# Kernel optimization log

Measured on AMD Instinct MI355X. Metric: run time of the kernel, lower is better.

## Reference

```python
"""Two-layer chunk-causal hybrid encoder trunk.

Layer 0 (even): RMSNorm -> one combined input projection whose columns are split between
  mixer A (RWKV-7 time mixing, 8 heads x 64) and mixer B (chunked attention with clipped
  relative-position bias, 8 heads x 64, own chunk + 8 previous chunks). Each branch carries
  a SiLU gate path of its own width. Gated outputs are concatenated -> one output projection
  -> residual add.
Layer 1 (odd): RMSNorm -> one combined input projection -> mixer C (gMLP spatial gating over
  groups of 128 positions, 8 channel groups with their own block-lower-triangular 128x128
  position-mixing matrices) times a SiLU gate path -> output projection -> residual add.
Final RMSNorm.

Input  x: (BATCH, SEQ, D_MODEL) float32.
Output  : (BATCH, SEQ, D_MODEL).
"""
import jax, jax.numpy as jnp
from jax import lax
import numpy as np

D_MODEL = 1024
BATCH = 16
SEQ = 2048
DEPTH = 2

CHUNK = 64
RW_HEAD_DIM = 64
RW_WIDTH = D_MODEL // 2
RW_HEADS = RW_WIDTH // RW_HEAD_DIM
DECAY_LORA = 64
AAA_LORA = 64
AT_HEAD_DIM = 64
AT_WIDTH = D_MODEL // 2
AT_HEADS = AT_WIDTH // AT_HEAD_DIM
LEFT_CHUNKS = 8
BAND_CHUNKS = LEFT_CHUNKS + 1
REL_CLIP = 2 * CHUNK
SG_CHUNK = 128
SG_WIDTH = D_MODEL
SG_GROUPS = 8
SG_GROUP_DIM = SG_WIDTH // SG_GROUPS
SHIFT_WIDTH = 3 * RW_WIDTH + DECAY_LORA + AAA_LORA
EVEN_IN = SHIFT_WIDTH + RW_WIDTH + 4 * AT_WIDTH
EVEN_MIX = RW_WIDTH + AT_WIDTH
ODD_IN = 3 * SG_WIDTH
RMS_EPS = 1e-6
LN_EPS = 1e-5
GN_EPS = 64e-5
NEG_INF = -1e30


def rmsnorm(x, g):
    x32 = x.astype(jnp.float32)
    y = x32 * lax.rsqrt(jnp.mean(x32 * x32, axis=-1, keepdims=True) + RMS_EPS)
    return (y * g.astype(jnp.float32)).astype(x.dtype)


def token_shift(p, mu):
    p_prev = jnp.pad(p, ((0, 0), (1, 0), (0, 0)))[:, :-1]
    return p + (p_prev - p) * mu


def rwkv7_mix(p_r, p_k, p_v, p_wd, p_ad, w0, w2, a0, a2, k_k, k_a, r_k, lnx_g, lnx_b):
    B, S, W = p_r.shape
    H, N = RW_HEADS, RW_HEAD_DIM
    f32 = jnp.float32
    r = p_r.astype(f32)
    k = p_k.astype(f32)
    v = p_v.astype(f32)
    w = -jax.nn.softplus(-(w0.astype(f32) + jnp.tanh(p_wd.astype(f32)) @ w2.astype(f32))) - 0.5
    decay = jnp.exp(-jnp.exp(w))
    a = jax.nn.sigmoid(a0.astype(f32) + p_ad.astype(f32) @ a2.astype(f32))
    heads = lambda t: t.reshape(B, S, H, N)
    kk = heads(k * k_k.astype(f32))
    kk = kk / jnp.maximum(jnp.sqrt(jnp.sum(kk * kk, axis=-1, keepdims=True)), 1e-12)
    k = k * (1.0 + (a - 1.0) * k_a.astype(f32))
    r_h, k_h, v_h, a_h = heads(r), heads(k), heads(v), heads(a)
    tm = lambda t: jnp.moveaxis(t, 1, 0)

    def step(state, inp):
        r_t, w_t, k_t, v_t, a_t, b_t = inp
        sa = jnp.einsum('bhvk,bhk->bhv', state, a_t)
        state = (state * w_t[:, :, None, :]
                 + sa[..., None] * b_t[:, :, None, :]
                 + v_t[..., None] * k_t[:, :, None, :])
        y_t = jnp.einsum('bhvk,bhk->bhv', state, r_t)
        return state, y_t

    s0 = jnp.zeros((B, H, N, N), f32)
    _, y = lax.scan(step, s0, (tm(r_h), tm(heads(decay)), tm(k_h), tm(v_h), tm(-kk), tm(kk * a_h)))
    y = jnp.moveaxis(y, 0, 1)
    mu = jnp.mean(y, axis=-1, keepdims=True)
    var = jnp.mean(jnp.square(y - mu), axis=-1, keepdims=True)
    y = ((y - mu) * lax.rsqrt(var + GN_EPS)).reshape(B, S, W)
    y = y * lnx_g.astype(f32) + lnx_b.astype(f32)
    bonus = jnp.sum(r_h * k_h * r_k.astype(f32), axis=-1, keepdims=True) * v_h
    y = y + bonus.reshape(B, S, W)
    return y.astype(p_r.dtype)


def chunk_attention(q, k, v, bias_table):
    B, S, W = q.shape
    H, Dh, L = AT_HEADS, AT_HEAD_DIM, CHUNK
    NC = S // L
    to_chunks = lambda t: t.reshape(B, NC, L, H, Dh).transpose(0, 3, 1, 2, 4)
    pad = ((0, 0), (0, 0), (LEFT_CHUNKS, 0), (0, 0), (0, 0))
    qc = to_chunks(q)
    kp = jnp.pad(to_chunks(k), pad)
    vp = jnp.pad(to_chunks(v), pad)
    qi = jnp.arange(L)
    kj = jnp.arange(BAND_CHUNKS * L)
    rel = LEFT_CHUNKS * L + qi[:, None] - kj[None, :]
    idx = jnp.clip(rel, -REL_CLIP, REL_CLIP) + REL_CLIP
    bias = bias_table[:, idx].astype(jnp.float32)
    scale = 1.0 / np.sqrt(Dh)

    def one_chunk(args):
        q_blk, c = args
        kb = lax.dynamic_slice_in_dim(kp, c, BAND_CHUNKS, axis=2).reshape(B, H, BAND_CHUNKS * L, Dh)
        vb = lax.dynamic_slice_in_dim(vp, c, BAND_CHUNKS, axis=2).reshape(B, H, BAND_CHUNKS * L, Dh)
        s = jnp.einsum('bhqd,bhkd->bhqk', q_blk, kb).astype(jnp.float32) * scale + bias
        valid = kj >= (LEFT_CHUNKS - c) * L
        s = jnp.where(valid[None, None, None, :], s, NEG_INF)
        p = jax.nn.softmax(s, axis=-1)
        return jnp.einsum('bhqk,bhkd->bhqd', p.astype(vb.dtype), vb)

    out = lax.map(one_chunk, (jnp.moveaxis(qc, 2, 0), jnp.arange(NC)))
    return out.transpose(1, 0, 3, 2, 4).reshape(B, S, W)


def spatial_gating(u, v, ln_g, ln_b, sg_w, sg_b):
    B, S, W = u.shape
    NB = S // SG_CHUNK
    v32 = v.astype(jnp.float32)
    mu = jnp.mean(v32, axis=-1, keepdims=True)
    var = jnp.mean(jnp.square(v32 - mu), axis=-1, keepdims=True)
    v = ((v32 - mu) * lax.rsqrt(var + LN_EPS) * ln_g.astype(jnp.float32)
         + ln_b.astype(jnp.float32)).astype(u.dtype)
    pos = jnp.arange(SG_CHUNK)
    mask = (pos[None, :] // CHUNK) <= (pos[:, None] // CHUNK)
    w = sg_w * mask[None].astype(sg_w.dtype)
    vb = v.reshape(B, NB, SG_CHUNK, SG_GROUPS, SG_GROUP_DIM)
    sv = jnp.einsum('gij,bnjgc->bnigc', w, vb) + sg_b.T[None, None, :, :, None]
    return u * sv.reshape(B, S, W)


def even_layer(h, g, w_in, shift_mu, w0, w2, a0, a2, k_k, k_a, r_k, lnx_g, lnx_b, att_bias, w_out):
    p = rmsnorm(h, g) @ w_in
    p_shift = token_shift(p[..., :SHIFT_WIDTH], shift_mu)
    p_r, p_k, p_v, p_wd, p_ad = jnp.split(
        p_shift, [RW_WIDTH, 2 * RW_WIDTH, 3 * RW_WIDTH, 3 * RW_WIDTH + DECAY_LORA], axis=-1)
    rest = p[..., SHIFT_WIDTH:]
    gate_a, q_b, k_b, v_b, gate_b = jnp.split(
        rest, [RW_WIDTH, RW_WIDTH + AT_WIDTH, RW_WIDTH + 2 * AT_WIDTH, RW_WIDTH + 3 * AT_WIDTH], axis=-1)
    y_a = rwkv7_mix(p_r, p_k, p_v, p_wd, p_ad, w0, w2, a0, a2, k_k, k_a, r_k, lnx_g, lnx_b)
    y_a = y_a * jax.nn.silu(gate_a)
    y_b = chunk_attention(q_b, k_b, v_b, att_bias) * jax.nn.silu(gate_b)
    return h + jnp.concatenate([y_a, y_b], axis=-1) @ w_out


def odd_layer(h, g, w_in, ln_g, ln_b, sg_w, sg_b, w_out):
    p = rmsnorm(h, g) @ w_in
    u, v, gate = jnp.split(p, [SG_WIDTH, 2 * SG_WIDTH], axis=-1)
    y = spatial_gating(jax.nn.gelu(u), jax.nn.gelu(v), ln_g, ln_b, sg_w, sg_b)
    return h + (y * jax.nn.silu(gate)) @ w_out


def setup_inputs(seed: int = 0) -> dict:
    key = jax.random.key(seed)
    ks = jax.random.split(key, 24)
    ne = (DEPTH + 1) // 2
    no = DEPTH // 2
    nrm = lambda k, shape, s: jax.random.normal(k, shape, jnp.float32) * s
    return {
        "x": nrm(ks[0], (BATCH, SEQ, D_MODEL), 1.0),
        "norm_g": 1.0 + nrm(ks[1], (DEPTH, D_MODEL), 0.01),
        "w_in_e": nrm(ks[2], (ne, D_MODEL, EVEN_IN), D_MODEL ** -0.5),
        "shift_mu": jax.random.uniform(ks[3], (ne, SHIFT_WIDTH), jnp.float32),
        "rw_w0": jax.random.uniform(ks[4], (ne, RW_WIDTH), jnp.float32, -4.0, 1.0),
        "rw_w2": nrm(ks[5], (ne, DECAY_LORA, RW_WIDTH), 0.5 * DECAY_LORA ** -0.5),
        "rw_a0": nrm(ks[6], (ne, RW_WIDTH), 0.1),
        "rw_a2": nrm(ks[7], (ne, AAA_LORA, RW_WIDTH), 0.5 * AAA_LORA ** -0.5),
        "rw_kk": 0.85 + nrm(ks[8], (ne, RW_WIDTH), 0.02),
        "rw_ka": 1.0 + nrm(ks[9], (ne, RW_WIDTH), 0.02),
        "rw_rk": nrm(ks[10], (ne, RW_HEADS, RW_HEAD_DIM), 0.1),
        "rw_lnx_g": 1.0 + nrm(ks[11], (ne, RW_WIDTH), 0.01),
        "rw_lnx_b": nrm(ks[12], (ne, RW_WIDTH), 0.01),
        "att_bias": nrm(ks[13], (ne, AT_HEADS, 2 * REL_CLIP + 1), 0.1),
        "w_out_e": nrm(ks[14], (ne, EVEN_MIX, D_MODEL), 0.5 * EVEN_MIX ** -0.5),
        "w_in_o": nrm(ks[15], (no, D_MODEL, ODD_IN), D_MODEL ** -0.5),
        "sg_ln_g": 1.0 + nrm(ks[16], (no, SG_WIDTH), 0.01),
        "sg_ln_b": nrm(ks[17], (no, SG_WIDTH), 0.01),
        "sg_w": nrm(ks[18], (no, SG_GROUPS, SG_CHUNK, SG_CHUNK), SG_CHUNK ** -0.5),
        "sg_b": 1.0 + nrm(ks[19], (no, SG_GROUPS, SG_CHUNK), 0.01),
        "w_out_o": nrm(ks[20], (no, SG_WIDTH, D_MODEL), 0.5 * SG_WIDTH ** -0.5),
        "final_g": 1.0 + nrm(ks[21], (D_MODEL,), 0.01),
    }


def reference(x, norm_g, w_in_e, shift_mu, rw_w0, rw_w2, rw_a0, rw_a2, rw_kk, rw_ka, rw_rk,
              rw_lnx_g, rw_lnx_b, att_bias, w_out_e, w_in_o, sg_ln_g, sg_ln_b, sg_w, sg_b,
              w_out_o, final_g):
    h = x
    for layer in range(DEPTH):
        i = layer // 2
        if layer % 2 == 0:
            h = even_layer(h, norm_g[layer], w_in_e[i], shift_mu[i], rw_w0[i], rw_w2[i], rw_a0[i],
                           rw_a2[i], rw_kk[i], rw_ka[i], rw_rk[i], rw_lnx_g[i], rw_lnx_b[i],
                           att_bias[i], w_out_e[i])
        else:
            h = odd_layer(h, norm_g[layer], w_in_o[i], sg_ln_g[i], sg_ln_b[i], sg_w[i], sg_b[i],
                          w_out_o[i])
    return rmsnorm(h, final_g)
```

## Files before the change

kernel.hip:

```cpp
#if defined(__HIP_DEVICE_COMPILE__)
#pragma clang attribute push(__attribute__((target("no-packed-fp32-ops"))), apply_to = function)
#endif
#include <hip/hip_runtime.h>
#include <hip/hip_cooperative_groups.h>
#include <cstdio>
#include <cstdint>
namespace cg = cooperative_groups;
#ifndef USE_PG8
#define USE_PG8 1
#endif
#ifndef N_LAUNCH_MODE
#define N_LAUNCH_MODE 1
#endif
#ifndef PHMASK
#define PHMASK 0x1ff
#endif
#ifndef USE_NAIVE_MIX
#define USE_NAIVE_MIX 0
#endif
#ifndef PROBE
#define PROBE 0
#endif
#ifndef USE_XBAR
#define USE_XBAR 1
#endif
namespace pg8 {
#define PG8_LAS __attribute__((address_space(3)))
typedef unsigned short bf16_t;
typedef short bf16x8 __attribute__((ext_vector_type(8)));
typedef float f32x4 __attribute__((ext_vector_type(4)));
typedef unsigned u32x4 __attribute__((ext_vector_type(4)));
constexpr int BM = 256, BK = 64, HALF = 128, HTB = HALF * BK * 2  , STAGE_BYTES = 8 * HTB, NXCD = 8, WGM = 8;

__host__ __device__ __forceinline__ int lds_byte(int r, int c) { const int st = (r >> 4) * 2 + (c >> 5), rr = r & 15, cc = c & 31, ob = rr * 64 + cc * 2; return st * 1024 + (ob ^ (((ob >> 9) & 1) << 5)); }
__host__ __device__ __forceinline__ void stage_rc(int b, int& R, int& C) { const int st = b / 1024, sb = b % 1024, swz = sb ^ (((sb >> 9) & 1) << 5); R = (st >> 1) * 16 + swz / 64; C = (st & 1) * 32 + (swz % 64) / 2; }
__host__ __device__ __forceinline__ int perm32(int rho) { const int n = rho >> 4, i = rho & 15; return 8 * (i >> 2) + 4 * n + (i & 3); }

struct Unit { int pm, pn; };
struct Gemm { const bf16_t* A; const bf16_t* Bt; int M, N, K; };

struct StaticOrder {
    int nM, nN, nwg, G, c;
    __host__ __device__ void init(int M, int N, int G_, int c_) { nM = M / BM; nN = N / BM; nwg = nM * nN; G = G_; c = c_; }
    __host__ __device__ bool next(int i, Unit& u) const {
        const long L = (long)i * G + c; if (L >= nwg) return false;
        int wgid = (int)L; { const int q = nwg / NXCD, r = nwg % NXCD, xcd = wgid % NXCD, off = wgid / NXCD; wgid = (xcd < r ? xcd * (q + 1) : r * (q + 1) + (xcd - r) * q) + off; }
        const int nig = WGM * nN, gid = wgid / nig, fm = gid * WGM, gsz = (nM - fm) < WGM ? (nM - fm) : WGM;
        u.pm = fm + ((wgid % nig) % gsz); u.pn = (wgid % nig) / gsz; return true;
    }
    __device__ __forceinline__ void a_ready(const Unit&) const {}
    __device__ __forceinline__ void done(const Unit&) const {}
};

__device__ __forceinline__ unsigned cvt_pk_bf16(float lo, float hi) { unsigned r; asm volatile("v_cvt_pk_bf16_f32 %0, %1, %2" : "=v"(r) : "v"(lo), "v"(hi)); return r; }
typedef float f32x2 __attribute__((ext_vector_type(2)));
__device__ __forceinline__ f32x2 gelu_pk(f32x2 v) {
    const f32x2 av = __builtin_elementwise_abs(v), d = av * 0.2316418882f + 1.0f;
    f32x2 t; t.x = __builtin_amdgcn_rcpf(d.x); t.y = __builtin_amdgcn_rcpf(d.y);
    f32x2 q = t * 0.5307027145f + (-0.7265760135f); q = q * t + 0.7107068705f; q = q * t + (-0.142248368f); q = q * t + 0.127414796f; q = q * t;
    const f32x2 s = (v * v) * (-0.72134752044f);
    f32x2 e; e.x = __builtin_amdgcn_exp2f(s.x); e.y = __builtin_amdgcn_exp2f(s.y);
    const f32x2 m = v * (q * e), r = v - m;
    f32x2 o; o.x = v.x < 0.f ? m.x : r.x; o.y = v.y < 0.f ? m.y : r.y; return o;
}

template <int ACT  > struct EpiBf16 {
    static constexpr bool PERM = true, AFTER_DRAIN = false; static_assert(ACT == 0 || ACT == 1, "EpiBf16: ACT is 0 (none) or 1 (gelu_pk)");
    bf16_t* O; int ldc; const float* bias; int split_cols; size_t split_stride; float scale0;
    __device__ __forceinline__ void operator()(const f32x4 (&acc)[2][2][4][2], const Unit& u, int wr, int wc, int fr, int fq) const {
        const int row0 = u.pm * BM + wr * 64 + fr; int colt = u.pn * BM; bf16_t* base = O;
        float sc = 1.f; if (split_cols) { const int t = colt / split_cols; base += (size_t)t * split_stride; colt -= t * split_cols; if (t == 0) sc = scale0; }
        const int col0 = colt + wc * 32 + 8 * fq, bcol0 = u.pn * BM + wc * 32 + 8 * fq;
        f32x4 bv[2][2];
#pragma unroll
        for (int bj = 0; bj < 2; ++bj)
#pragma unroll
            for (int n = 0; n < 2; ++n) bv[bj][n] = bias ? *(const f32x4*)(bias + bcol0 + bj * HALF + 4 * n) : (f32x4){0.f, 0.f, 0.f, 0.f};
#pragma unroll
        for (int ai = 0; ai < 2; ++ai)
#pragma unroll
            for (int m = 0; m < 4; ++m) { bf16_t* rowp = base + (size_t)(row0 + ai * HALF + m * 16) * ldc + col0;
#pragma unroll
                for (int bj = 0; bj < 2; ++bj) { f32x4 v0 = acc[ai][bj][m][0] + bv[bj][0], v1 = acc[ai][bj][m][1] + bv[bj][1];
                    if (ACT == 1) { f32x2 a = gelu_pk((f32x2){v0[0], v0[1]}), b = gelu_pk((f32x2){v0[2], v0[3]}), c = gelu_pk((f32x2){v1[0], v1[1]}), d = gelu_pk((f32x2){v1[2], v1[3]});
                        v0 = (f32x4){a.x, a.y, b.x, b.y}; v1 = (f32x4){c.x, c.y, d.x, d.y}; }
                    v0 = v0 * sc; v1 = v1 * sc; u32x4 w; w.x = cvt_pk_bf16(v0[0], v0[1]); w.y = cvt_pk_bf16(v0[2], v0[3]); w.z = cvt_pk_bf16(v1[0], v1[1]); w.w = cvt_pk_bf16(v1[2], v1[3]);
                    *(u32x4*)(rowp + bj * HALF) = w; } }
    }
};
template <class Epi, class Sched, bool ALIGN_EPI = false, bool SP2 = false>
__device__ __forceinline__ void gemm_phase(PG8_LAS unsigned char* lds, const Gemm g, const Sched& S, const Epi& E) {
    const int tid = threadIdx.x, wid = __builtin_amdgcn_readfirstlane(tid >> 6), lane = tid & 63, wr = wid >> 2, wc = wid & 3, fr = lane & 15, fq = lane >> 4;
    const int K = g.K, nt = K / BK;
    unsigned voffA[2], voffB[2];
#pragma unroll
    for (int i = 0; i < 2; ++i) { int R, C; stage_rc(tid * 16 + i * 8192, R, C); const int Rb = Epi::PERM ? ((R & ~31) + perm32(R & 31)) : R;
        voffA[i] = (unsigned)(R * K + C) * 2u; voffB[i] = (unsigned)(Rb * K + C) * 2u; }
    const size_t kstep = (size_t)(BK * 2);
    const size_t hstep = (size_t)HALF * K * 2;
    const size_t tstep = 2 * hstep;
    const unsigned ldsw = (unsigned)wid * 1024u;
    const int aoff = lds_byte(wr * 64 + fr, fq * 8), boff = lds_byte(wc * 32 + fr, fq * 8);
#define PG8_SA(b, h) (((b) * 2 + (h)) * HTB)
#define PG8_SB(b, h) ((4 + (b) * 2 + (h)) * HTB)
#define PG8_STAGE(bufoff, gbase, voff) do { _Pragma("unroll") for (int _i = 0; _i < 2; ++_i) \
        __builtin_amdgcn_global_load_lds((const unsigned*)((const char*)(gbase) + (voff)[_i]), (PG8_LAS unsigned*)(lds + (bufoff) + ldsw + _i * 8192), 16, 0, 0); } while (0)
#define PG8_LDA(dst, b, h) do { _Pragma("unroll") for (int m = 0; m < 4; ++m) _Pragma("unroll") for (int k = 0; k < 2; ++k) dst[m][k] = *(const PG8_LAS bf16x8*)(lds + PG8_SA(b, h) + aoff + m * 2048 + k * 1024); } while (0)
#define PG8_LDB(dst, b, h) do { _Pragma("unroll") for (int n = 0; n < 2; ++n) _Pragma("unroll") for (int k = 0; k < 2; ++k) dst[n][k] = *(const PG8_LAS bf16x8*)(lds + PG8_SB(b, h) + boff + n * 2048 + k * 1024); } while (0)
#define PG8_MMA(ai, bj, At, Bt) do { __builtin_amdgcn_s_setprio(1); _Pragma("unroll") for (int m = 0; m < 4; ++m) _Pragma("unroll") for (int n = 0; n < 2; ++n) _Pragma("unroll") for (int k = 0; k < 2; ++k) \
        acc[ai][bj][m][n] = __builtin_amdgcn_mfma_f32_16x16x32_bf16(Bt[n][k], At[m][k], acc[ai][bj][m][n], 0, 0, 0); __builtin_amdgcn_s_setprio(0); } while (0)
#define PG8_WAIT_V(n) asm volatile("s_waitcnt vmcnt(" #n ")" ::: "memory")
#define PG8_WAIT_L(n) asm volatile("s_waitcnt lgkmcnt(" #n ")" ::: "memory")
#define PG8_BAR __builtin_amdgcn_s_barrier()
#define PG8_SCHED __builtin_amdgcn_sched_barrier(0)
    Unit cur, nxt; int ui = 0;
    if (!S.next(0, cur)) return;
    f32x4 acc[2][2][4][2];
#pragma unroll
    for (int a = 0; a < 2; ++a)
#pragma unroll
        for (int b = 0; b < 2; ++b)
#pragma unroll
            for (int m = 0; m < 4; ++m)
#pragma unroll
                for (int n = 0; n < 2; ++n) acc[a][b][m][n] = (f32x4){0.f, 0.f, 0.f, 0.f};
    bf16x8 At[4][2], B0[2][2], B1[2][2];
    const char* cA = (const char*)g.A + (size_t)cur.pm * tstep; const char* cB = (const char*)g.Bt + (size_t)cur.pn * tstep;
    S.a_ready(cur);
    if constexpr (SP2) {
        PG8_STAGE(PG8_SB(0, 0), cB, voffB); PG8_STAGE(PG8_SB(0, 1), cB + hstep, voffB); PG8_STAGE(PG8_SA(0, 0), cA, voffA); PG8_STAGE(PG8_SA(0, 1), cA + hstep, voffA);
        if (wr == 1) PG8_BAR;
        PG8_WAIT_V(2); PG8_BAR;
        PG8_STAGE(PG8_SB(1, 0), cB + kstep, voffB); PG8_STAGE(PG8_SA(1, 0), cA + kstep, voffA); PG8_STAGE(PG8_SB(1, 1), cB + hstep + kstep, voffB);
        PG8_WAIT_V(6); PG8_BAR;
    } else {
        PG8_STAGE(PG8_SB(0, 0), cB, voffB); PG8_STAGE(PG8_SA(0, 0), cA, voffA); PG8_STAGE(PG8_SB(0, 1), cB + hstep, voffB); PG8_STAGE(PG8_SA(0, 1), cA + hstep, voffA);
        if (wr == 1) PG8_BAR;
        PG8_WAIT_V(4); PG8_BAR;
        PG8_STAGE(PG8_SB(1, 0), cB + kstep, voffB); PG8_STAGE(PG8_SA(1, 0), cA + kstep, voffA); PG8_STAGE(PG8_SB(1, 1), cB + hstep + kstep, voffB);
        PG8_WAIT_V(6); PG8_BAR;
    }
    for (;;) {
        const bool has_next = S.next(ui + 1, nxt);
        const char* nA = has_next ? (const char*)g.A + (size_t)nxt.pm * tstep : cA; const char* nB = has_next ? (const char*)g.Bt + (size_t)nxt.pn * tstep : cB;
        for (int t = 0; t < nt; t += 2) {
            const bool last = (t == nt - 2);
            const char* a1 = cA + (size_t)(t + 1) * kstep;
            const char* a2 = last ? nA : cA + (size_t)(t + 2) * kstep; const char* b2 = last ? nB : cB + (size_t)(t + 2) * kstep;
            const char* a3 = a2 + kstep; const char* b3 = b2 + kstep;
            if (last && has_next) S.a_ready(nxt);
            if constexpr (SP2) {
            PG8_LDB(B0, 0, 0); PG8_LDB(B1, 0, 1); PG8_SCHED; PG8_LDA(At, 0, 0); PG8_STAGE(PG8_SA(1, 1), a1 + hstep, voffA);
            PG8_WAIT_V(8); PG8_WAIT_L(0); PG8_BAR; PG8_MMA(0, 0, At, B0); PG8_MMA(0, 1, At, B1); PG8_BAR; PG8_SCHED;
            PG8_LDA(At, 0, 1); PG8_STAGE(PG8_SB(0, 0), b2, voffB); PG8_STAGE(PG8_SB(0, 1), b2 + hstep, voffB); PG8_STAGE(PG8_SA(0, 0), a2, voffA);
            PG8_WAIT_V(8); PG8_WAIT_L(0); PG8_BAR; PG8_MMA(1, 0, At, B0); PG8_MMA(1, 1, At, B1); PG8_BAR; PG8_SCHED;
            PG8_LDB(B0, 1, 0); PG8_LDB(B1, 1, 1); PG8_SCHED; PG8_LDA(At, 1, 0); PG8_STAGE(PG8_SA(0, 1), a2 + hstep, voffA);
            PG8_WAIT_V(8); PG8_WAIT_L(0); PG8_BAR; PG8_MMA(0, 0, At, B0); PG8_MMA(0, 1, At, B1); PG8_BAR; PG8_SCHED;
            PG8_LDA(At, 1, 1); PG8_STAGE(PG8_SB(1, 0), b3, voffB); PG8_STAGE(PG8_SB(1, 1), b3 + hstep, voffB); PG8_STAGE(PG8_SA(1, 0), a3, voffA);
            PG8_WAIT_V(8); PG8_WAIT_L(0); PG8_BAR; PG8_MMA(1, 0, At, B0); PG8_MMA(1, 1, At, B1); PG8_BAR; PG8_SCHED;
            } else {
            PG8_LDB(B0, 0, 0); PG8_SCHED; PG8_LDA(At, 0, 0); PG8_STAGE(PG8_SA(1, 1), a1 + hstep, voffA);
            PG8_WAIT_L(8); PG8_BAR; PG8_WAIT_L(0); PG8_MMA(0, 0, At, B0); PG8_BAR; PG8_SCHED;
            PG8_LDB(B1, 0, 1); PG8_STAGE(PG8_SB(0, 0), b2, voffB);
            PG8_BAR; PG8_WAIT_L(0); PG8_MMA(0, 1, At, B1); PG8_BAR;
            PG8_LDA(At, 0, 1); PG8_STAGE(PG8_SA(0, 0), a2, voffA);
            PG8_BAR; PG8_WAIT_L(0); PG8_MMA(1, 0, At, B0); PG8_BAR; PG8_SCHED;
            PG8_STAGE(PG8_SB(0, 1), b2 + hstep, voffB);
            PG8_WAIT_V(6); PG8_BAR; PG8_MMA(1, 1, At, B1); PG8_BAR;
            PG8_LDB(B0, 1, 0); PG8_SCHED; PG8_LDA(At, 1, 0); PG8_STAGE(PG8_SA(0, 1), a2 + hstep, voffA);
            PG8_WAIT_L(8); PG8_BAR; PG8_WAIT_L(0); PG8_MMA(0, 0, At, B0); PG8_BAR; PG8_SCHED;
            PG8_LDB(B1, 1, 1); PG8_STAGE(PG8_SB(1, 0), b3, voffB);
            PG8_BAR; PG8_WAIT_L(0); PG8_MMA(0, 1, At, B1); PG8_BAR;
            PG8_LDA(At, 1, 1); PG8_STAGE(PG8_SA(1, 0), a3, voffA);
            PG8_BAR; PG8_WAIT_L(0); PG8_MMA(1, 0, At, B0); PG8_BAR; PG8_SCHED;
            PG8_STAGE(PG8_SB(1, 1), b3 + hstep, voffB);
            PG8_WAIT_V(6); PG8_BAR; PG8_MMA(1, 1, At, B1); PG8_BAR;
            }
        }
        if constexpr (ALIGN_EPI) { if (wr == 0) PG8_BAR; }
        if constexpr (!Epi::AFTER_DRAIN) { E(acc, cur, wr, wc, fr, fq); S.done(cur); }
        if (!has_next) break;
#pragma unroll
        for (int a = 0; a < 2; ++a)
#pragma unroll
            for (int b = 0; b < 2; ++b)
#pragma unroll
                for (int m = 0; m < 4; ++m)
#pragma unroll
                    for (int n = 0; n < 2; ++n) acc[a][b][m][n] = (f32x4){0.f, 0.f, 0.f, 0.f};
        cur = nxt; cA = nA; cB = nB; ++ui;
        if constexpr (ALIGN_EPI) { if (wr == 1) PG8_BAR; }
    }
    PG8_WAIT_V(0);
    if constexpr (!ALIGN_EPI) { if (wr == 0) PG8_BAR; }
    PG8_BAR;
    if constexpr (Epi::AFTER_DRAIN) { E.fused(acc, cur, wr, wc, fr, fq, lds, wid, lane); S.done(cur); }
#undef PG8_SA
#undef PG8_SB
#undef PG8_STAGE
#undef PG8_LDA
#undef PG8_LDB
#undef PG8_MMA
#undef PG8_WAIT_V
#undef PG8_WAIT_L
#undef PG8_BAR
#undef PG8_SCHED
}
}

namespace mk {
typedef unsigned short bf16_t;
typedef float f32x4 __attribute__((ext_vector_type(4)));
typedef unsigned u32x4 __attribute__((ext_vector_type(4)));
typedef unsigned u32x2 __attribute__((ext_vector_type(2)));
typedef float f32x2 __attribute__((ext_vector_type(2)));
#define LAS __attribute__((address_space(3)))

constexpr int BATCH = 16, SEQ = 2048, DM = 1024, M = BATCH * SEQ;
constexpr int NA = 1792, NB = 2560, N1 = NA + NB;
constexpr int N3 = 3072;
constexpr int EVEN_IN = 4224, SHIFT_W = 1664;
constexpr float RMS_EPS = 1e-6f, LN_EPS = 1e-5f, GN_EPS = 64e-5f;
constexpr int NTHR = 512;

constexpr size_t MiB = 1u << 20;
constexpr size_t WS_CTR = 768 * 1024;
constexpr size_t WS_LW = 23 * MiB + 512 * 1024;
constexpr size_t WS_SGW = 23 * MiB;
constexpr size_t WS_RS0 = 0, WS_RS1 = 128 * 1024, WS_RS2 = 256 * 1024, WS_VSUM = 384 * 1024, WS_VSQ = 512 * 1024, WS_BON = 1 * MiB;
constexpr size_t WS_BAR = 2 * MiB;
constexpr size_t WS_W1T = 4 * MiB, WS_W2T = 13 * MiB, WS_W3T = 15 * MiB, WS_W4T = 21 * MiB;
constexpr size_t WS_XN = 24 * MiB;
constexpr size_t WS_PA = 88 * MiB;
constexpr size_t WS_PB = 200 * MiB;
constexpr size_t WS_YMIX = 360 * MiB;
constexpr size_t WS_TAIL = 424 * MiB;
constexpr size_t WS_VRAW = 448 * MiB;
constexpr size_t WS_END = 480 * MiB;
constexpr int RSZ = 12544;
constexpr size_t WS_P1 = WS_PA;
constexpr int LDS_BYTES = 147456;

struct Args {
    const float* in[22];
    float* out; unsigned char* ws;
    int lo, hi;
};
enum { I_X = 0, I_NORMG, I_WINE, I_SHMU, I_W0, I_W2, I_A0, I_A2, I_KK, I_KA, I_RK, I_LNXG, I_LNXB, I_ABIAS, I_WOUTE, I_WINO, I_SGLNG, I_SGLNB, I_SGW, I_SGB, I_WOUTO, I_FG };

__device__ __forceinline__ unsigned short f2bf(float f) { unsigned u = __float_as_uint(f); return (unsigned short)((u + 0x7fffu + ((u >> 16) & 1u)) >> 16); }
__device__ __forceinline__ float bf2f(unsigned short h) { return __uint_as_float((unsigned)h << 16); }
typedef __bf16 bf2_t __attribute__((ext_vector_type(2)));
__device__ __forceinline__ unsigned pk2(float lo, float hi) { const f32x2 v = {lo, hi}; const bf2_t b = __builtin_convertvector(v, bf2_t); return __builtin_bit_cast(unsigned, b); }
__device__ __forceinline__ float bflo(unsigned w) { return __uint_as_float(w << 16); }
__device__ __forceinline__ float bfhi(unsigned w) { return __uint_as_float(w & 0xffff0000u); }
__device__ __forceinline__ float wave_sum(float v) {
#pragma unroll
    for (int o = 1; o < 64; o <<= 1) v += __shfl_xor(v, o);
    return v;
}
__device__ __forceinline__ float sigmoidf_(float x) { return 1.0f / (1.0f + __expf(-x)); }
__device__ __forceinline__ float siluf_(float x) { return x * sigmoidf_(x); }
__device__ __forceinline__ float gelu_tanh(float x) { const float y = 0.7978845608028654f * (x + 0.044715f * x * x * x); return x * sigmoidf_(2.0f * y); }

__device__ __forceinline__ void phase_prologue(const Args& a, unsigned char* ldsb) {
    const int tid = threadIdx.x, lane = tid & 63, wave = tid >> 6;
    unsigned char* ws = a.ws;
    const int gtid = blockIdx.x * NTHR + tid, nthr = gridDim.x * NTHR;
    {
        LAS float* scr = (LAS float*)((LAS unsigned char*)ldsb + wave * 8448);
        constexpr int NB1 = N1 / 32, NB2 = 32, NB3 = N3 / 32, NB4 = 32, NITEM = (NB1 + NB2 + NB3 + NB4) * 16;
        for (int it = blockIdx.x * 8 + wave; it < NITEM; it += gridDim.x * 8) {
            int nb = it >> 4; const int k0 = (it & 15) * 64;
            const float* src; const float* g; int N, col0; bf16_t* dst; bool zero = false;
            if (nb < NB1) { const int n0 = nb * 32; src = a.in[I_WINE]; g = a.in[I_NORMG]; N = EVEN_IN; dst = (bf16_t*)(ws + WS_W1T) + (size_t)n0 * 1024;
                if (n0 < SHIFT_W) col0 = n0; else if (n0 < NA) { col0 = 0; zero = true; } else col0 = n0 - (NA - SHIFT_W); }
            else if ((nb -= NB1) < NB2) { src = a.in[I_WOUTE]; g = nullptr; N = 1024; col0 = nb * 32; dst = (bf16_t*)(ws + WS_W2T) + (size_t)col0 * 1024; }
            else if ((nb -= NB2) < NB3) { src = a.in[I_WINO]; g = a.in[I_NORMG] + 1024; N = N3; col0 = nb * 32; dst = (bf16_t*)(ws + WS_W3T) + (size_t)col0 * 1024; }
            else { nb -= NB3; src = a.in[I_WOUTO]; g = nullptr; N = 1024; col0 = nb * 32; dst = (bf16_t*)(ws + WS_W4T) + (size_t)col0 * 1024; }
#pragma unroll 8
            for (int i = 0; i < 32; ++i) { const int kk = 2 * i + (lane >> 5); float x = zero ? 0.f : src[(size_t)(k0 + kk) * N + col0 + (lane & 31)]; if (g) x *= g[k0 + kk]; scr[kk * 33 + (lane & 31)] = x; }
            asm volatile("s_waitcnt lgkmcnt(0)" ::: "memory");
            const int c8 = lane & 7;
#pragma unroll
            for (int j = 0; j < 4; ++j) { const int n = (lane >> 3) + 8 * j; const LAS float* sp = scr + (8 * c8) * 33 + n;
                u32x4 o; o.x = pk2(sp[0 * 33], sp[1 * 33]); o.y = pk2(sp[2 * 33], sp[3 * 33]); o.z = pk2(sp[4 * 33], sp[5 * 33]); o.w = pk2(sp[6 * 33], sp[7 * 33]);
                *(u32x4*)(dst + (size_t)n * 1024 + k0 + 8 * c8) = o; }
            asm volatile("s_waitcnt lgkmcnt(0)" ::: "memory");
        }
    }
    const float* x = a.in[I_X]; bf16_t* XN = (bf16_t*)(ws + WS_XN); float* rs0 = (float*)(ws + WS_RS0);
    const int gw = blockIdx.x * 8 + wave, NGW = gridDim.x * 8;
    for (int m = gw; m < M; m += NGW) {
        const f32x4* xr = (const f32x4*)(x + (size_t)m * DM) + lane; float s = 0.f; f32x4 v[4];
#pragma unroll
        for (int j = 0; j < 4; ++j) { v[j] = xr[64 * j]; s += (v[j].x * v[j].x + v[j].y * v[j].y) + (v[j].z * v[j].z + v[j].w * v[j].w); }
        s = wave_sum(s);
        u32x2* o = (u32x2*)(XN + (size_t)m * DM) + lane;
#pragma unroll
        for (int j = 0; j < 4; ++j) { u32x2 w; w.x = pk2(v[j].x, v[j].y); w.y = pk2(v[j].z, v[j].w); o[64 * j] = w; }
        if (lane == 0) rs0[m] = s;
    }
    float* rs1 = (float*)(ws + WS_RS1); float* rs2 = (float*)(ws + WS_RS2); float* vsum = (float*)(ws + WS_VSUM); float* vsq = (float*)(ws + WS_VSQ);
    for (int i = gtid; i < M; i += nthr) { rs1[i] = 0.f; rs2[i] = 0.f; vsum[i] = 0.f; vsq[i] = 0.f; }
    { bf16_t* LW = (bf16_t*)(ws + WS_LW); const float* w2 = a.in[I_W2]; const float* a2 = a.in[I_A2];
      for (int i = gtid; i < 2 * 512 * 64; i += nthr) { const int j = i & 63, cc = (i >> 6) & 511, mat = i >> 15; LW[i] = f2bf((mat ? a2 : w2)[j * 512 + cc]); } }
    { bf16_t* SGW = (bf16_t*)(ws + WS_SGW); const float* sgw = a.in[I_SGW];
      for (int i = gtid; i < 8 * 128 * 128; i += nthr) { const int jj = i & 127, ii = (i >> 7) & 127; SGW[i] = f2bf(((jj >> 6) <= (ii >> 6)) ? sgw[i] : 0.f); } }
}

struct EpiG1 {
    const float* rs0; bf16_t* PA; bf16_t* PB;
    static constexpr int NSTAT = 0;
    __device__ __forceinline__ void commit(int, float, float) const {}
    __device__ __forceinline__ f32x2 operator()(int row, int col, f32x4 v0, f32x4 v1) const {
        const float rinv = rsqrtf(rs0[row] * (1.0f / DM) + RMS_EPS);
        v0 = v0 * rinv; v1 = v1 * rinv;
        u32x4 w; w.x = pk2(v0[0], v0[1]); w.y = pk2(v0[2], v0[3]); w.z = pk2(v1[0], v1[1]); w.w = pk2(v1[2], v1[3]);
        bf16_t* dst = col < NA ? PA + (size_t)row * NA + col : PB + (size_t)row * NB + (col - NA);
        *(u32x4*)dst = w;
        return (f32x2){0.f, 0.f};
    }
};
struct EpiG2 {
    const float* x; float* out; bf16_t* HB; float* rs1;
    static constexpr int NSTAT = 1;
    __device__ __forceinline__ void commit(int row, float s0, float) const { unsafeAtomicAdd(rs1 + row, s0); }
    __device__ __forceinline__ f32x2 operator()(int row, int col, f32x4 v0, f32x4 v1) const {
        const size_t off = (size_t)row * DM + col;
        v0 = v0 + *(const f32x4*)(x + off); v1 = v1 + *(const f32x4*)(x + off + 4);
        *(f32x4*)(out + off) = v0; *(f32x4*)(out + off + 4) = v1;
        u32x4 w; w.x = pk2(v0[0], v0[1]); w.y = pk2(v0[2], v0[3]); w.z = pk2(v1[0], v1[1]); w.w = pk2(v1[2], v1[3]);
        *(u32x4*)(HB + off) = w;
        const float s = (v0[0] * v0[0] + v0[1] * v0[1]) + (v0[2] * v0[2] + v0[3] * v0[3]) + (v1[0] * v1[0] + v1[1] * v1[1]) + (v1[2] * v1[2] + v1[3] * v1[3]);
        return (f32x2){s, 0.f};
    }
};
struct EpiG3 {
    const float* rs1; bf16_t* P1; float* vsum; float* vsq;
    static constexpr int NSTAT = 2;
    __device__ __forceinline__ void commit(int row, float s0, float s1) const { if (s1 != 0.f) { unsafeAtomicAdd(vsum + row, s0); unsafeAtomicAdd(vsq + row, s1); } }
    __device__ __forceinline__ f32x2 operator()(int row, int col, f32x4 v0, f32x4 v1) const {
        f32x2 ret = (f32x2){0.f, 0.f};
        const float rinv = rsqrtf(rs1[row] * (1.0f / DM) + RMS_EPS);
        float v[8];
#pragma unroll
        for (int j = 0; j < 4; ++j) { v[j] = v0[j] * rinv; v[4 + j] = v1[j] * rinv; }
        if (col < 2048) {
#pragma unroll
            for (int j = 0; j < 8; ++j) v[j] = gelu_tanh(v[j]);
            if (col >= 1024) {
                float s = 0.f, q = 0.f;
#pragma unroll
                for (int j = 0; j < 8; ++j) { s += v[j]; q += v[j] * v[j]; }
                ret = (f32x2){s, q};
            }
        } else {
#pragma unroll
            for (int j = 0; j < 8; ++j) v[j] = siluf_(v[j]);
        }
        u32x4 w; w.x = pk2(v[0], v[1]); w.y = pk2(v[2], v[3]); w.z = pk2(v[4], v[5]); w.w = pk2(v[6], v[7]);
        *(u32x4*)(P1 + (size_t)row * N3 + col) = w;
        return ret;
    }
};
struct EpiG4 {
    float* out; float* rs2;
    static constexpr int NSTAT = 1;
    __device__ __forceinline__ void commit(int row, float s0, float) const { unsafeAtomicAdd(rs2 + row, s0); }
    __device__ __forceinline__ f32x2 operator()(int row, int col, f32x4 v0, f32x4 v1) const {
        const size_t off = (size_t)row * DM + col;
        v0 = v0 + *(const f32x4*)(out + off); v1 = v1 + *(const f32x4*)(out + off + 4);
        *(f32x4*)(out + off) = v0; *(f32x4*)(out + off + 4) = v1;
        const float s = (v0[0] * v0[0] + v0[1] * v0[1]) + (v0[2] * v0[2] + v0[3] * v0[3]) + (v1[0] * v1[0] + v1[1] * v1[1]) + (v1[2] * v1[2] + v1[3] * v1[3]);
        return (f32x2){s, 0.f};
    }
};

template <class F> struct EpiAdapt {
    static constexpr bool PERM = true, AFTER_DRAIN = false;
    F f;
    __device__ __forceinline__ void operator()(const pg8::f32x4 (&acc)[2][2][4][2], const pg8::Unit& u, int wr, int wc, int fr, int fq) const {
#pragma unroll
        for (int ai = 0; ai < 2; ++ai)
#pragma unroll
            for (int m = 0; m < 4; ++m) {
                const int row = u.pm * 256 + ai * 128 + wr * 64 + m * 16 + fr;
                f32x2 st = (f32x2){0.f, 0.f};
#pragma unroll
                for (int bj = 0; bj < 2; ++bj) { const int col = u.pn * 256 + bj * 128 + wc * 32 + 8 * fq; const f32x2 r = f(row, col, acc[ai][bj][m][0], acc[ai][bj][m][1]); st = st + r; }
                if (F::NSTAT >= 1) { st.x += __shfl_xor(st.x, 16); st.x += __shfl_xor(st.x, 32); }
                if (F::NSTAT >= 2) { st.y += __shfl_xor(st.y, 16); st.y += __shfl_xor(st.y, 32); }
                if (F::NSTAT >= 1 && fq == 0) f.commit(row, st.x, st.y);
            }
    }
};

template <class F> __device__ __forceinline__ void gemm_naive(float* lds, const bf16_t* A, const bf16_t* Bt, int Mm, int N, int K, const F& f) {
    const int tid = threadIdx.x, ty = tid >> 4, tx = tid & 15;
    float* As = lds; float* Bs = lds + 32 * 132;
    const int ntn = N / 128, ntiles = (Mm / 128) * ntn;
    for (int tile = blockIdx.x; tile < ntiles; tile += gridDim.x) {
        const int tm = tile / ntn, tn = tile % ntn;
        float acc[4][8];
#pragma unroll
        for (int i = 0; i < 4; ++i)
#pragma unroll
            for (int j = 0; j < 8; ++j) acc[i][j] = 0.f;
        for (int k0 = 0; k0 < K; k0 += 32) {
            { const int row = tid >> 2, kc = (tid & 3) * 8;
              const u32x4 va = *(const u32x4*)(A + (size_t)(tm * 128 + row) * K + k0 + kc);
              const u32x4 vb = *(const u32x4*)(Bt + (size_t)(tn * 128 + row) * K + k0 + kc);
              As[(kc + 0) * 132 + row] = bflo(va.x); As[(kc + 1) * 132 + row] = bfhi(va.x); As[(kc + 2) * 132 + row] = bflo(va.y); As[(kc + 3) * 132 + row] = bfhi(va.y);
              As[(kc + 4) * 132 + row] = bflo(va.z); As[(kc + 5) * 132 + row] = bfhi(va.z); As[(kc + 6) * 132 + row] = bflo(va.w); As[(kc + 7) * 132 + row] = bfhi(va.w);
              Bs[(kc + 0) * 132 + row] = bflo(vb.x); Bs[(kc + 1) * 132 + row] = bfhi(vb.x); Bs[(kc + 2) * 132 + row] = bflo(vb.y); Bs[(kc + 3) * 132 + row] = bfhi(vb.y);
              Bs[(kc + 4) * 132 + row] = bflo(vb.z); Bs[(kc + 5) * 132 + row] = bfhi(vb.z); Bs[(kc + 6) * 132 + row] = bflo(vb.w); Bs[(kc + 7) * 132 + row] = bfhi(vb.w); }
            __syncthreads();
#pragma unroll 8
            for (int kk = 0; kk < 32; ++kk) {
                const f32x4 a4 = *(const f32x4*)(As + kk * 132 + ty * 4);
                const f32x4 b0 = *(const f32x4*)(Bs + kk * 132 + tx * 8), b1 = *(const f32x4*)(Bs + kk * 132 + tx * 8 + 4);
#pragma unroll
                for (int i = 0; i < 4; ++i) {
#pragma unroll
                    for (int j = 0; j < 4; ++j) { acc[i][j] += a4[i] * b0[j]; acc[i][4 + j] += a4[i] * b1[j]; }
                }
            }
            __syncthreads();
        }
#pragma unroll
        for (int i = 0; i < 4; ++i) { const f32x2 r = f(tm * 128 + ty * 4 + i, tn * 128 + tx * 8, (f32x4){acc[i][0], acc[i][1], acc[i][2], acc[i][3]}, (f32x4){acc[i][4], acc[i][5], acc[i][6], acc[i][7]}); if (F::NSTAT >= 1) f.commit(tm * 128 + ty * 4 + i, r.x, r.y); }
    }
}

template <class F> __device__ __forceinline__ void gemm_any(unsigned char* lds, const bf16_t* A, const bf16_t* Bt, int Mm, int N, int K, const F& f) {
#if USE_PG8
    pg8::Gemm g{A, Bt, Mm, N, K}; pg8::StaticOrder S; S.init(Mm, N, (int)gridDim.x, (int)blockIdx.x);
    EpiAdapt<F> E{f};
    pg8::gemm_phase<EpiAdapt<F>, pg8::StaticOrder, true, true>((PG8_LAS unsigned char*)lds, g, S, E);
#else
    gemm_naive((float*)lds, A, Bt, Mm, N, K, f);
#endif
}

typedef short pbf16x8 __attribute__((ext_vector_type(8)));
template <int CTRL> __device__ __forceinline__ float pdpp_add(float x) { return x + __uint_as_float(__builtin_amdgcn_update_dpp(0, __float_as_uint(x), CTRL, 0xf, 0xf, true)); }
__device__ __forceinline__ float wave_sum_dpp(float x) {
    x = pdpp_add<0x128>(x); x = pdpp_add<0x124>(x); x = pdpp_add<0x122>(x); x = pdpp_add<0x121>(x);
    const unsigned u = __float_as_uint(x);
    return (__uint_as_float(__builtin_amdgcn_readlane(u, 0)) + __uint_as_float(__builtin_amdgcn_readlane(u, 16))) + (__uint_as_float(__builtin_amdgcn_readlane(u, 32)) + __uint_as_float(__builtin_amdgcn_readlane(u, 48)));
}
__device__ __forceinline__ unsigned char* rec_base(const Args& a, int u) {
    if (u < 80) return (unsigned char*)a.out + (size_t)u * 128 * RSZ;
    if (u < 118) return a.ws + WS_XN + (size_t)(u - 80) * 128 * RSZ;
    return a.ws + WS_TAIL + (size_t)(u - 118) * 128 * RSZ;
}
__device__ __forceinline__ void phase_prep(const Args& a, unsigned char* ldsb) {
    const int tid = threadIdx.x, lane = tid & 63, wave = tid >> 6, fr = lane & 15, quad = lane >> 4;
    unsigned char* ws = a.ws;
    const bf16_t* PA = (const bf16_t*)(ws + WS_PA);
    bf16_t* VR = (bf16_t*)(ws + WS_VRAW); float* BON = (float*)(ws + WS_BON);
    const float* mu = a.in[I_SHMU];
    LAS unsigned char* lds = (LAS unsigned char*)ldsb;
    constexpr int HAT_OFF = 69888;
    constexpr int XPB = 272;
    constexpr int RES_OFF = 4352;
    if (blockIdx.x == 0 && tid == 0) *(unsigned*)(ws + WS_CTR) = 0u;
    const int c = tid;
    const float w0 = a.in[I_W0][c], a0 = a.in[I_A0][c], kkc = a.in[I_KK][c], kac = a.in[I_KA][c], rkc = a.in[I_RK][c];
    const float mur = mu[c], muk = mu[512 + c], muv = mu[1024 + c];
    const bf16_t* LW = (const bf16_t*)(ws + WS_LW);
    pbf16x8 wf[2][4][2];
#pragma unroll
    for (int mat = 0; mat < 2; ++mat)
#pragma unroll
        for (int mt = 0; mt < 4; ++mt)
#pragma unroll
            for (int ks = 0; ks < 2; ++ks) wf[mat][mt][ks] = *(const pbf16x8*)(LW + (size_t)(mat * 512 + wave * 64 + mt * 16 + fr) * 64 + ks * 32 + 8 * quad);
    const int stok = tid >> 5, sj4 = (tid & 31) * 4;
    const f32x4 smu = *(const f32x4*)(mu + 1536 + sj4);
    for (int u = blockIdx.x; u < M / 16; u += gridDim.x) {
        const int t0 = u * 16;
        {   const int t = t0 + stok; const bool first = (t % SEQ) == 0;
            const u32x2 pw = *(const u32x2*)(PA + (size_t)t * NA + 1536 + sj4);
            u32x2 qw = pw; if (!first) qw = *(const u32x2*)(PA + (size_t)(t - 1) * NA + 1536 + sj4);
            float x0 = bflo(pw.x), x1 = bfhi(pw.x), x2 = bflo(pw.y), x3 = bfhi(pw.y);
            const float y0 = first ? 0.f : bflo(qw.x), y1 = first ? 0.f : bfhi(qw.x), y2 = first ? 0.f : bflo(qw.y), y3 = first ? 0.f : bfhi(qw.y);
            x0 += (y0 - x0) * smu.x; x1 += (y1 - x1) * smu.y; x2 += (y2 - x2) * smu.z; x3 += (y3 - x3) * smu.w;
            if (sj4 < 64) { x0 = 1.0f - 2.0f / (__expf(2.0f * x0) + 1.0f); x1 = 1.0f - 2.0f / (__expf(2.0f * x1) + 1.0f); x2 = 1.0f - 2.0f / (__expf(2.0f * x2) + 1.0f); x3 = 1.0f - 2.0f / (__expf(2.0f * x3) + 1.0f); }
            u32x2 o; o.x = pk2(x0, x1); o.y = pk2(x2, x3);
            *(LAS u32x2*)(lds + stok * XPB + sj4 * 2) = o; }
        __syncthreads();
#pragma unroll
        for (int mat = 0; mat < 2; ++mat)
#pragma unroll
            for (int mt = 0; mt < 4; ++mt) {
                f32x4 acc = (f32x4){0.f, 0.f, 0.f, 0.f};
#pragma unroll
                for (int ks = 0; ks < 2; ++ks) { const pbf16x8 xf = *(const LAS pbf16x8*)(lds + fr * XPB + (mat * 64 + ks * 32 + 8 * quad) * 2); acc = __builtin_amdgcn_mfma_f32_16x16x32_bf16(wf[mat][mt][ks], xf, acc, 0, 0, 0); }
                *(LAS f32x4*)(lds + RES_OFF + ((mat * 16 + fr) * 512 + wave * 64 + mt * 16 + 4 * quad) * 4) = acc;
            }
        __syncthreads();
        float rp, kp_, vp;
        { const bool first = (t0 % SEQ) == 0; const bf16_t* q = PA + (size_t)(t0 - 1) * NA;
          rp = first ? 0.f : bf2f(q[c]); kp_ = first ? 0.f : bf2f(q[512 + c]); vp = first ? 0.f : bf2f(q[1024 + c]); }
        unsigned char* rec = rec_base(a, (t0 / SEQ) * 8 + wave) + (size_t)((t0 % SEQ) / 16) * RSZ;
        LAS unsigned char* hb = lds + HAT_OFF + wave * 9216;
        float Pprev = 1.0f;
#pragma unroll 4
        for (int i = 0; i < 16; ++i) {
            const int t = t0 + i;
            const bf16_t* p = PA + (size_t)t * NA;
            const float rc = bf2f(p[c]), kc = bf2f(p[512 + c]), vc = bf2f(p[1024 + c]);
            const float r = rc + (rp - rc) * mur, k = kc + (kp_ - kc) * muk, v = vc + (vp - vc) * muv;
            rp = rc; kp_ = kc; vp = vc;
            const float z = *(const LAS float*)(lds + RES_OFF + (i * 512 + c) * 4) + w0;
            const float za = *(const LAS float*)(lds + RES_OFF + ((16 + i) * 512 + c) * 4) + a0;
            const float sp = fmaxf(-z, 0.f) + __logf(1.0f + __expf(-fabsf(z)));
            const float w = -sp - 0.5f;
            const float dec = __expf(-__expf(w));
            const float av = __builtin_amdgcn_rcpf(1.0f + __expf(-za));
            float kk = k * kkc; const float ss = wave_sum_dpp(kk * kk); kk = kk * __builtin_amdgcn_rcpf(fmaxf(__builtin_amdgcn_sqrtf(ss), 1e-12f));
            const float kn = k * (1.0f + (av - 1.0f) * kac);
            const float bon = wave_sum_dpp(r * kn * rkc);
            const float P = Pprev * dec, iP = __builtin_amdgcn_rcpf(P);
            LAS unsigned short* hat = (LAS unsigned short*)hb + i * 72 + lane;
            hat[0] = f2bf(-kk * Pprev); hat[1152] = f2bf(r * P); hat[2304] = f2bf(kk * av * iP); hat[3456] = f2bf(kn * iP);
            Pprev = P;
            const unsigned short vb16 = f2bf(v);
            VR[(size_t)t * 512 + c] = vb16;
            *(unsigned short*)(rec + 8192 + (lane >> 4) * 512 + ((i >> 2) * 16 + (lane & 15)) * 8 + (i & 3) * 2) = vb16;
            if (lane == 0) BON[t * 8 + wave] = bon;
        }
        *(float*)(rec + 12288 + lane * 4) = Pprev;
        asm volatile("s_waitcnt lgkmcnt(0)" ::: "memory");
        {
            pbf16x8 fa[2], fr2[2], fb[2], fk[2];
#pragma unroll
            for (int ks = 0; ks < 2; ++ks) { const int off = fr * 144 + (ks * 32 + 8 * quad) * 2;
                fa[ks] = *(const LAS pbf16x8*)(hb + off); fr2[ks] = *(const LAS pbf16x8*)(hb + 2304 + off); fb[ks] = *(const LAS pbf16x8*)(hb + 4608 + off); fk[ks] = *(const LAS pbf16x8*)(hb + 6912 + off); }
            f32x4 cba = (f32x4){0.f, 0.f, 0.f, 0.f}, cka = cba, cbr = cba, ckr = cba;
#pragma unroll
            for (int ks = 0; ks < 2; ++ks) { cba = __builtin_amdgcn_mfma_f32_16x16x32_bf16(fb[ks], fa[ks], cba, 0, 0, 0); cka = __builtin_amdgcn_mfma_f32_16x16x32_bf16(fk[ks], fa[ks], cka, 0, 0, 0);
                                             cbr = __builtin_amdgcn_mfma_f32_16x16x32_bf16(fb[ks], fr2[ks], cbr, 0, 0, 0); ckr = __builtin_amdgcn_mfma_f32_16x16x32_bf16(fk[ks], fr2[ks], ckr, 0, 0, 0); }
            float nn[4];
            {   float x0[4], x1[4], x2[4];
#pragma unroll
                for (int e = 0; e < 4; ++e) { const int j = 4 * quad + e; x0[e] = (j < fr) ? cka[e] : 0.f; x1[e] = (j <= fr) ? ckr[e] : 0.f; x2[e] = (j <= fr) ? cbr[e] : 0.f; nn[e] = (j < fr) ? cba[e] : 0.f; }
                u32x2 w; w.x = pk2(x0[0], x0[1]); w.y = pk2(x0[2], x0[3]); *(u32x2*)(rec + 10240 + lane * 8) = w;
                w.x = pk2(x1[0], x1[1]); w.y = pk2(x1[2], x1[3]); *(u32x2*)(rec + 10752 + lane * 8) = w;
                w.x = pk2(x2[0], x2[1]); w.y = pk2(x2[2], x2[3]); *(u32x2*)(rec + 11776 + lane * 8) = w; }
#pragma unroll
            for (int ks = 0; ks < 2; ++ks) {
                const u32x2 alo = *(const LAS u32x2*)(hb + fr * 144 + (32 * ks + 4 * quad) * 2), ahi = *(const LAS u32x2*)(hb + fr * 144 + (32 * ks + 16 + 4 * quad) * 2);
                const u32x2 rlo = *(const LAS u32x2*)(hb + 2304 + fr * 144 + (32 * ks + 4 * quad) * 2), rhi = *(const LAS u32x2*)(hb + 2304 + fr * 144 + (32 * ks + 16 + 4 * quad) * 2);
                *(u32x4*)(rec + ks * 1024 + lane * 16) = (u32x4){alo.x, alo.y, ahi.x, ahi.y};
                *(u32x4*)(rec + 2048 + ks * 1024 + lane * 16) = (u32x4){rlo.x, rlo.y, rhi.x, rhi.y};
            }
#pragma unroll
            for (int mt = 0; mt < 4; ++mt) {
                const LAS unsigned short* hB = (const LAS unsigned short*)(hb + 4608) + (4 * quad) * 72 + 16 * mt + fr;
                const LAS unsigned short* hK = (const LAS unsigned short*)(hb + 6912) + (4 * quad) * 72 + 16 * mt + fr;
                u32x4 o; o.x = (unsigned)hB[0] | ((unsigned)hB[72] << 16); o.y = (unsigned)hB[144] | ((unsigned)hB[216] << 16); o.z = (unsigned)hK[0] | ((unsigned)hK[72] << 16); o.w = (unsigned)hK[144] | ((unsigned)hK[216] << 16);
                *(u32x4*)(rec + 4096 + mt * 1024 + lane * 16) = o;
            }
            asm volatile("s_waitcnt lgkmcnt(0)" ::: "memory");
            LAS float* NL = (LAS float*)hb;
#pragma unroll
            for (int e = 0; e < 4; ++e) NL[(4 * quad + e) * 16 + fr] = nn[e];
            asm volatile("s_waitcnt lgkmcnt(0)" ::: "memory");
            float X[16];
#pragma unroll
            for (int l = 0; l < 16; ++l) X[l] = (l == fr) ? 1.0f : 0.f;
#pragma unroll
            for (int j = 14; j >= 0; --j) {
                const f32x4 n0 = ((const LAS f32x4*)NL)[j * 4], n1 = ((const LAS f32x4*)NL)[j * 4 + 1], n2 = ((const LAS f32x4*)NL)[j * 4 + 2], n3 = ((const LAS f32x4*)NL)[j * 4 + 3];
                const float nr[16] = {n0.x, n0.y, n0.z, n0.w, n1.x, n1.y, n1.z, n1.w, n2.x, n2.y, n2.z, n2.w, n3.x, n3.y, n3.z, n3.w};
                float acc = X[j];
#pragma unroll
                for (int l = j + 1; l < 16; ++l) acc = __builtin_fmaf(nr[l], X[l], acc);
                X[j] = acc;
            }
            float mv[4];
#pragma unroll
            for (int e = 0; e < 4; ++e) mv[e] = quad == 0 ? X[e] : (quad == 1 ? X[4 + e] : (quad == 2 ? X[8 + e] : X[12 + e]));
            u32x2 w; w.x = pk2(mv[0], mv[1]); w.y = pk2(mv[2], mv[3]); *(u32x2*)(rec + 11264 + lane * 8) = w;
            asm volatile("s_waitcnt lgkmcnt(0)" ::: "memory");
        }
    }
}

__device__ __forceinline__ float rdlane(float x, int k) { return __uint_as_float(__builtin_amdgcn_readlane(__float_as_uint(x), k)); }
__device__ __forceinline__ void phase_scan_naive(const Args& a) {
    const int tid = threadIdx.x, lane = tid & 63, wave = tid >> 6;
    if (wave != 0) return;
    unsigned char* ws = a.ws;
    const bf16_t* R = (const bf16_t*)a.out; const bf16_t* KP = R + (size_t)M * 512; const bf16_t* V = KP + (size_t)M * 512; const bf16_t* AN = V + (size_t)M * 512;
    bf16_t* YM = (bf16_t*)(ws + WS_YMIX); const float* DEC = (const float*)(ws + WS_XN); const float* BON = (const float*)(ws + WS_BON);
    const bf16_t* PB = (const bf16_t*)(ws + WS_PB);
    for (int u = blockIdx.x; u < BATCH * 8; u += gridDim.x) {
        const int b = u >> 3, h = u & 7;
        const float lg = a.in[I_LNXG][h * 64 + lane], lb = a.in[I_LNXB][h * 64 + lane];
        float s[64];
#pragma unroll
        for (int k = 0; k < 64; ++k) s[k] = 0.f;
        for (int t = 0; t < SEQ; ++t) {
            const int tok = b * SEQ + t; const size_t o = (size_t)tok * 512 + h * 64 + lane;
            const float ca = bf2f(AN[o]), cw = DEC[o], cb = bf2f(YM[(size_t)tok * 1024 + h * 64 + lane]), ck = bf2f(KP[o]), cr = bf2f(R[o]), vv = bf2f(V[o]);
            float sa = 0.f;
#pragma unroll
            for (int k = 0; k < 64; ++k) sa += s[k] * rdlane(ca, k);
            float y = 0.f;
#pragma unroll
            for (int k = 0; k < 64; ++k) { s[k] = s[k] * rdlane(cw, k) + sa * rdlane(cb, k) + vv * rdlane(ck, k); y += s[k] * rdlane(cr, k); }
            const float mean = wave_sum(y) * (1.0f / 64.0f); const float d = y - mean; const float var = wave_sum(d * d) * (1.0f / 64.0f);
            float yn = d * rsqrtf(var + GN_EPS) * lg + lb;
            yn += BON[tok * 8 + h] * vv;
            const float g = bf2f(PB[(size_t)tok * NB + h * 64 + lane]);
            YM[(size_t)tok * 1024 + h * 64 + lane] = f2bf(yn * siluf_(g));
        }
    }
}

__device__ __forceinline__ void phase_attn_naive(const Args& a) {
    const int tid = threadIdx.x, lane = tid & 63, wave = tid >> 6;
    unsigned char* ws = a.ws;
    const bf16_t* PB = (const bf16_t*)(ws + WS_PB); bf16_t* YM = (bf16_t*)(ws + WS_YMIX);
    for (int u = blockIdx.x * 8 + wave; u < BATCH * 8 * 32; u += gridDim.x * 8) {
        const int c = u & 31, h = (u >> 5) & 7, b = u >> 8;
        const int t = b * SEQ + c * 64 + lane;
        float q[64], acc[64];
        { const u32x4* qp = (const u32x4*)(PB + (size_t)t * NB + 512 + h * 64);
#pragma unroll
          for (int i = 0; i < 8; ++i) { const u32x4 w = qp[i]; q[8 * i] = bflo(w.x) * 0.125f; q[8 * i + 1] = bfhi(w.x) * 0.125f; q[8 * i + 2] = bflo(w.y) * 0.125f; q[8 * i + 3] = bfhi(w.y) * 0.125f;
              q[8 * i + 4] = bflo(w.z) * 0.125f; q[8 * i + 5] = bfhi(w.z) * 0.125f; q[8 * i + 6] = bflo(w.w) * 0.125f; q[8 * i + 7] = bfhi(w.w) * 0.125f; } }
#pragma unroll
        for (int d = 0; d < 64; ++d) acc[d] = 0.f;
        float m = -1e30f, l = 0.f;
        const float* bt = a.in[I_ABIAS] + h * 257;
        const int k0 = (c - 8 > 0 ? c - 8 : 0) * 64, k1 = (c + 1) * 64;
        for (int kj = k0; kj < k1; ++kj) {
            const bf16_t* kr = PB + (size_t)(b * SEQ + kj) * NB + 1024 + h * 64;
            float s = 0.f;
#pragma unroll
            for (int i = 0; i < 8; ++i) { const u32x4 w = ((const u32x4*)kr)[i];
                s += q[8 * i] * bflo(w.x) + q[8 * i + 1] * bfhi(w.x) + q[8 * i + 2] * bflo(w.y) + q[8 * i + 3] * bfhi(w.y) + q[8 * i + 4] * bflo(w.z) + q[8 * i + 5] * bfhi(w.z) + q[8 * i + 6] * bflo(w.w) + q[8 * i + 7] * bfhi(w.w); }
            int rel = c * 64 + lane - kj; rel = rel < -128 ? -128 : (rel > 128 ? 128 : rel);
            s += bt[rel + 128];
            const float mn = fmaxf(m, s), al = __expf(m - mn), p = __expf(s - mn);
            l = l * al + p; m = mn;
            const bf16_t* vr = kr + 512;
#pragma unroll
            for (int i = 0; i < 8; ++i) { const u32x4 w = ((const u32x4*)vr)[i];
                acc[8 * i] = acc[8 * i] * al + p * bflo(w.x); acc[8 * i + 1] = acc[8 * i + 1] * al + p * bfhi(w.x); acc[8 * i + 2] = acc[8 * i + 2] * al + p * bflo(w.y); acc[8 * i + 3] = acc[8 * i + 3] * al + p * bfhi(w.y);
                acc[8 * i + 4] = acc[8 * i + 4] * al + p * bflo(w.z); acc[8 * i + 5] = acc[8 * i + 5] * al + p * bfhi(w.z); acc[8 * i + 6] = acc[8 * i + 6] * al + p * bflo(w.w); acc[8 * i + 7] = acc[8 * i + 7] * al + p * bfhi(w.w); }
        }
        const float il = 1.0f / l;
        const u32x4* gp = (const u32x4*)(PB + (size_t)t * NB + 2048 + h * 64);
        u32x4* op = (u32x4*)(YM + (size_t)t * 1024 + 512 + h * 64);
#pragma unroll
        for (int i = 0; i < 8; ++i) { const u32x4 g = gp[i]; u32x4 o;
            o.x = pk2(acc[8 * i] * il * siluf_(bflo(g.x)), acc[8 * i + 1] * il * siluf_(bfhi(g.x))); o.y = pk2(acc[8 * i + 2] * il * siluf_(bflo(g.y)), acc[8 * i + 3] * il * siluf_(bfhi(g.y)));
            o.z = pk2(acc[8 * i + 4] * il * siluf_(bflo(g.z)), acc[8 * i + 5] * il * siluf_(bfhi(g.z))); o.w = pk2(acc[8 * i + 6] * il * siluf_(bflo(g.w)), acc[8 * i + 7] * il * siluf_(bfhi(g.w)));
            op[i] = o; }
    }
}


typedef _Float16 h8 __attribute__((ext_vector_type(8)));
typedef _Float16 h4 __attribute__((ext_vector_type(4)));
typedef short bf16x8 __attribute__((ext_vector_type(8)));
template <int CTRL> __device__ __forceinline__ float dpp_add(float x) { return x + __uint_as_float(__builtin_amdgcn_update_dpp(0, __float_as_uint(x), CTRL, 0xf, 0xf, true)); }
__device__ __forceinline__ float red8(float x) { x = dpp_add<0xB1>(x); x = dpp_add<0x4E>(x); x = dpp_add<0x141>(x); return x; }
__device__ __forceinline__ float red16(float x) { x = dpp_add<0x128>(x); x = dpp_add<0x124>(x); x = dpp_add<0x122>(x); x = dpp_add<0x121>(x); return x; }
constexpr int SC_PH = 0, SC_VV = 40960, SC_SC = 57344, SC_YY = 57856;
constexpr int TC = 32;

__device__ __forceinline__ void scan_unit(const Args& a, LAS unsigned char* lds, int u) {
    const int tid = threadIdx.x, lane = tid & 63, wave = tid >> 6;
    const int b = u >> 3, h = u & 7;
    unsigned char* ws = a.ws;
    const bf16_t* R = (const bf16_t*)a.out; const bf16_t* KP = R + (size_t)M * 512; const bf16_t* V = KP + (size_t)M * 512; const bf16_t* AN = V + (size_t)M * 512;
    bf16_t* YM = (bf16_t*)(ws + WS_YMIX); const float* DEC = (const float*)(ws + WS_XN); const float* BON = (const float*)(ws + WS_BON);
    const bf16_t* PB = (const bf16_t*)(ws + WS_PB);
    const int st = tid >> 4, sq = tid & 15;
    const int row = wave * 8 + (lane >> 3), cg = lane & 7;
    const int colbase = h * 64 + 4 * sq;
    const f32x4 lg = *(const f32x4*)(a.in[I_LNXG] + colbase), lb = *(const f32x4*)(a.in[I_LNXB] + colbase);
    float s[8];
#pragma unroll
    for (int j = 0; j < 8; ++j) s[j] = 0.f;
    u32x2 gR, gK, gV, gA, gB; f32x4 gD;
#define SC_GLOAD(c) do { const size_t tok_ = (size_t)b * SEQ + (c) * TC + st; const size_t o_ = tok_ * 512 + colbase; \
        gR = *(const u32x2*)(R + o_); gK = *(const u32x2*)(KP + o_); gV = *(const u32x2*)(V + o_); gA = *(const u32x2*)(AN + o_); \
        gB = *(const u32x2*)(YM + tok_ * 1024 + colbase); gD = *(const f32x4*)(DEC + o_); } while (0)
#define SC_STAGE(buf) do { \
        const float r0 = bflo(gR.x), r1 = bfhi(gR.x), r2 = bflo(gR.y), r3 = bfhi(gR.y); \
        const float k0 = bflo(gK.x), k1 = bfhi(gK.x), k2 = bflo(gK.y), k3 = bfhi(gK.y); \
        const float b0 = bflo(gB.x), b1 = bfhi(gB.x), b2 = bflo(gB.y), b3 = bfhi(gB.y); \
        LAS h4* ph4 = (LAS h4*)(lds + SC_PH) + (size_t)(((buf) * TC + st) * 5) * 16 + sq; \
        ph4[0]  = (h4){(_Float16)bflo(gA.x), (_Float16)bfhi(gA.x), (_Float16)bflo(gA.y), (_Float16)bfhi(gA.y)}; \
        ph4[16] = (h4){(_Float16)(1.0f - gD.x), (_Float16)(1.0f - gD.y), (_Float16)(1.0f - gD.z), (_Float16)(1.0f - gD.w)}; \
        ph4[32] = (h4){(_Float16)b0, (_Float16)b1, (_Float16)b2, (_Float16)b3}; \
        ph4[48] = (h4){(_Float16)k0, (_Float16)k1, (_Float16)k2, (_Float16)k3}; \
        ph4[64] = (h4){(_Float16)(gD.x * r0), (_Float16)(gD.y * r1), (_Float16)(gD.z * r2), (_Float16)(gD.w * r3)}; \
        *((LAS f32x4*)(lds + SC_VV) + ((buf) * TC + st) * 16 + sq) = (f32x4){bflo(gV.x), bfhi(gV.x), bflo(gV.y), bfhi(gV.y)}; \
        float br_ = (b0 * r0 + b1 * r1) + (b2 * r2 + b3 * r3), kr_ = (k0 * r0 + k1 * r1) + (k2 * r2 + k3 * r3); \
        br_ = red16(br_); kr_ = red16(kr_); \
        if (sq == 0) *((LAS f32x2*)(lds + SC_SC) + (buf) * TC + st) = (f32x2){br_, kr_}; } while (0)
    SC_GLOAD(0); SC_STAGE(0);
    __syncthreads();
    for (int c = 0; c < SEQ / TC; ++c) {
        const int buf = c & 1;
        if (c + 1 < SEQ / TC) SC_GLOAD(c + 1);
        const size_t tokE = (size_t)b * SEQ + c * TC + st;
        const u32x2 gG = *(const u32x2*)(PB + tokE * NB + colbase);
        const float bon = BON[tokE * 8 + h];
        {
            const LAS h8* ph8 = (const LAS h8*)(lds + SC_PH) + buf * TC * 40 + cg;
            const LAS float* vvp = (const LAS float*)(lds + SC_VV) + buf * TC * 64 + row;
            const LAS f32x2* scp = (const LAS f32x2*)(lds + SC_SC) + buf * TC;
            LAS float* yyp = (LAS float*)(lds + SC_YY) + row;
            h8 cA = ph8[0], cE = ph8[8], cB = ph8[16], cK = ph8[24], cW = ph8[32]; float cv = vvp[0]; f32x2 cs = scp[0];
#pragma unroll 2
            for (int t = 0; t < TC; ++t) {
                const int tn = (t + 1 < TC) ? t + 1 : t;
                const h8 nA = ph8[tn * 40], nE = ph8[tn * 40 + 8], nB = ph8[tn * 40 + 16], nK = ph8[tn * 40 + 24], nW = ph8[tn * 40 + 32]; const float nv = vvp[tn * 64]; const f32x2 ns = scp[tn];
                float sa0 = 0.f, sa1 = 0.f, yw0 = 0.f, yw1 = 0.f;
#pragma unroll
                for (int j = 0; j < 4; ++j) { sa0 = __builtin_fmaf(s[j], (float)cA[j], sa0); sa1 = __builtin_fmaf(s[4 + j], (float)cA[4 + j], sa1);
                                              yw0 = __builtin_fmaf(s[j], (float)cW[j], yw0); yw1 = __builtin_fmaf(s[4 + j], (float)cW[4 + j], yw1); }
                float sa = red8(sa0 + sa1), yw = red8(yw0 + yw1);
#pragma unroll
                for (int j = 0; j < 8; ++j) { float uu = __builtin_fmaf(sa, (float)cB[j], s[j]); uu = __builtin_fmaf(cv, (float)cK[j], uu); s[j] = __builtin_fmaf(-(float)cE[j], s[j], uu); }
                const float y = yw + sa * cs.x + cv * cs.y;
                yyp[t * 64] = y;
                cA = nA; cE = nE; cB = nB; cK = nK; cW = nW; cv = nv; cs = ns;
            }
        }
        __syncthreads();
        {
            const f32x4 y4 = *((const LAS f32x4*)(lds + SC_YY) + st * 16 + sq);
            const f32x4 v4 = *((const LAS f32x4*)(lds + SC_VV) + (buf * TC + st) * 16 + sq);
            const float mean = red16((y4.x + y4.y) + (y4.z + y4.w)) * (1.0f / 64.0f);
            const f32x4 d = y4 - mean;
            const float var = red16((d.x * d.x + d.y * d.y) + (d.z * d.z + d.w * d.w)) * (1.0f / 64.0f);
            const float rstd = rsqrtf(var + GN_EPS);
            f32x4 o = d * rstd * lg + lb + v4 * bon;
            o.x *= siluf_(bflo(gG.x)); o.y *= siluf_(bfhi(gG.x)); o.z *= siluf_(bflo(gG.y)); o.w *= siluf_(bfhi(gG.y));
            u32x2 w; w.x = pk2(o.x, o.y); w.y = pk2(o.z, o.w);
            *(u32x2*)(YM + tokE * 1024 + colbase) = w;
        }
        if (c + 1 < SEQ / TC) SC_STAGE(buf ^ 1);
        __syncthreads();
    }
#undef SC_GLOAD
#undef SC_STAGE
}


struct ChOps { u32x4 Aa[2], Ar[2], Abk[4]; u32x2 Acka, Ackr, Aminv, Acbr, Vb; f32x4 P[4]; };
__device__ __forceinline__ void ch_load(ChOps& o, const unsigned char* rec, int nt, int lane, int quad) {
#pragma unroll
    for (int ks = 0; ks < 2; ++ks) { o.Aa[ks] = *(const u32x4*)(rec + ks * 1024 + lane * 16); o.Ar[ks] = *(const u32x4*)(rec + 2048 + ks * 1024 + lane * 16); }
#pragma unroll
    for (int mt = 0; mt < 4; ++mt) { o.Abk[mt] = *(const u32x4*)(rec + 4096 + mt * 1024 + lane * 16); o.P[mt] = *(const f32x4*)(rec + 12288 + (16 * mt + 4 * quad) * 4); }
    o.Vb = *(const u32x2*)(rec + 8192 + nt * 512 + lane * 8);
    o.Acka = *(const u32x2*)(rec + 10240 + lane * 8); o.Ackr = *(const u32x2*)(rec + 10752 + lane * 8); o.Aminv = *(const u32x2*)(rec + 11264 + lane * 8); o.Acbr = *(const u32x2*)(rec + 11776 + lane * 8);
}
__device__ __forceinline__ bf16x8 asbf(u32x4 v) { return __builtin_bit_cast(bf16x8, v); }
__device__ __forceinline__ void scan_unit_chunked(const Args& a, LAS unsigned char* lds, int u) {
    const int tid = threadIdx.x, lane = tid & 63, wave = tid >> 6, fr = lane & 15, quad = lane >> 4;
    const int b = u >> 3, h = u & 7;
    unsigned char* ws = a.ws;
    const bf16_t* VR = (const bf16_t*)(ws + WS_VRAW); bf16_t* YM = (bf16_t*)(ws + WS_YMIX); const float* BON = (const float*)(ws + WS_BON);
    const bf16_t* PB = (const bf16_t*)(ws + WS_PB);
    const unsigned char* recs = rec_base(a, u);
    LAS float* YY = (LAS float*)lds;
    const int etok = tid >> 3, er8 = (tid & 7) * 8;
    const f32x4 lg0 = *(const f32x4*)(a.in[I_LNXG] + h * 64 + er8), lg1 = *(const f32x4*)(a.in[I_LNXG] + h * 64 + er8 + 4);
    const f32x4 lb0 = *(const f32x4*)(a.in[I_LNXB] + h * 64 + er8), lb1 = *(const f32x4*)(a.in[I_LNXB] + h * 64 + er8 + 4);
    f32x4 S[4];
#pragma unroll
    for (int mt = 0; mt < 4; ++mt) S[mt] = (f32x4){0.f, 0.f, 0.f, 0.f};
    ChOps cur;
    if (wave < 4) ch_load(cur, recs, wave, lane, quad);
    for (int g = 0; g < SEQ / 64; ++g) {
        const size_t tokE = (size_t)b * SEQ + g * 64 + etok;
        const u32x4 ev = *(const u32x4*)(VR + tokE * 512 + h * 64 + er8);
        const u32x4 eg = *(const u32x4*)(PB + tokE * NB + h * 64 + er8);
        const float bon = BON[tokE * 8 + h];
        if (wave < 4) {
#pragma unroll
            for (int cc = 0; cc < 4; ++cc) {
                const int cidx = g * 4 + cc;
                ChOps nxt;
                ch_load(nxt, recs + (size_t)(cidx + 1 < SEQ / 16 ? cidx + 1 : cidx) * RSZ, wave, lane, quad);
                u32x4 sb[2];
#pragma unroll
                for (int ks = 0; ks < 2; ++ks) { sb[ks].x = pk2(S[2 * ks][0], S[2 * ks][1]); sb[ks].y = pk2(S[2 * ks][2], S[2 * ks][3]);
                                                 sb[ks].z = pk2(S[2 * ks + 1][0], S[2 * ks + 1][1]); sb[ks].w = pk2(S[2 * ks + 1][2], S[2 * ks + 1][3]); }
                const u32x4 vb = (u32x4){cur.Vb.x, cur.Vb.y, 0u, 0u};
                f32x4 rhs = (f32x4){0.f, 0.f, 0.f, 0.f}, hv = rhs;
#pragma unroll
                for (int ks = 0; ks < 2; ++ks) { rhs = __builtin_amdgcn_mfma_f32_16x16x32_bf16(asbf(cur.Aa[ks]), asbf(sb[ks]), rhs, 0, 0, 0); hv = __builtin_amdgcn_mfma_f32_16x16x32_bf16(asbf(cur.Ar[ks]), asbf(sb[ks]), hv, 0, 0, 0); }
                rhs = __builtin_amdgcn_mfma_f32_16x16x32_bf16(asbf((u32x4){cur.Acka.x, cur.Acka.y, 0u, 0u}), asbf(vb), rhs, 0, 0, 0);
                hv = __builtin_amdgcn_mfma_f32_16x16x32_bf16(asbf((u32x4){cur.Ackr.x, cur.Ackr.y, 0u, 0u}), asbf(vb), hv, 0, 0, 0);
                const u32x4 rb = (u32x4){pk2(rhs[0], rhs[1]), pk2(rhs[2], rhs[3]), 0u, 0u};
                const f32x4 sa = __builtin_amdgcn_mfma_f32_16x16x32_bf16(asbf((u32x4){cur.Aminv.x, cur.Aminv.y, 0u, 0u}), asbf(rb), (f32x4){0.f, 0.f, 0.f, 0.f}, 0, 0, 0);
                const u32x4 svb = (u32x4){pk2(sa[0], sa[1]), pk2(sa[2], sa[3]), cur.Vb.x, cur.Vb.y};
                const f32x4 y = __builtin_amdgcn_mfma_f32_16x16x32_bf16(asbf((u32x4){cur.Acbr.x, cur.Acbr.y, 0u, 0u}), asbf(svb), hv, 0, 0, 0);
#pragma unroll
                for (int mt = 0; mt < 4; ++mt) { S[mt] = __builtin_amdgcn_mfma_f32_16x16x32_bf16(asbf(cur.Abk[mt]), asbf(svb), S[mt], 0, 0, 0); S[mt] = S[mt] * cur.P[mt]; }
#pragma unroll
                for (int jj = 0; jj < 4; ++jj) YY[(cc * 16 + 4 * quad + jj) * 64 + 16 * wave + fr] = y[jj];
                cur = nxt;
            }
        }
        __syncthreads();
        {
            const f32x4 y0 = *(const LAS f32x4*)(YY + etok * 64 + er8), y1 = *(const LAS f32x4*)(YY + etok * 64 + er8 + 4);
            const float mean = red8(((y0.x + y0.y) + (y0.z + y0.w)) + ((y1.x + y1.y) + (y1.z + y1.w))) * (1.0f / 64.0f);
            const f32x4 d0 = y0 - mean, d1 = y1 - mean;
            const float var = red8(((d0.x * d0.x + d0.y * d0.y) + (d0.z * d0.z + d0.w * d0.w)) + ((d1.x * d1.x + d1.y * d1.y) + (d1.z * d1.z + d1.w * d1.w))) * (1.0f / 64.0f);
            const float rstd = rsqrtf(var + GN_EPS);
            const f32x4 v0 = (f32x4){bflo(ev.x), bfhi(ev.x), bflo(ev.y), bfhi(ev.y)}, v1 = (f32x4){bflo(ev.z), bfhi(ev.z), bflo(ev.w), bfhi(ev.w)};
            f32x4 o0 = d0 * rstd * lg0 + lb0 + v0 * bon, o1 = d1 * rstd * lg1 + lb1 + v1 * bon;
            o0.x *= siluf_(bflo(eg.x)); o0.y *= siluf_(bfhi(eg.x)); o0.z *= siluf_(bflo(eg.y)); o0.w *= siluf_(bfhi(eg.y));
            o1.x *= siluf_(bflo(eg.z)); o1.y *= siluf_(bfhi(eg.z)); o1.z *= siluf_(bflo(eg.w)); o1.w *= siluf_(bfhi(eg.w));
            u32x4 w; w.x = pk2(o0.x, o0.y); w.y = pk2(o0.z, o0.w); w.z = pk2(o1.x, o1.y); w.w = pk2(o1.z, o1.w);
            *(u32x4*)(YM + tokE * 1024 + h * 64 + er8) = w;
        }
        __syncthreads();
    }
}

constexpr int AT_KS = 0, AT_VT = 18432, AT_BT = 36864, AT_PITCH = 144;
__device__ __forceinline__ void attn_unit(const Args& a, LAS unsigned char* lds, int u) {
    const int tid = threadIdx.x, lane = tid & 63, wave = tid >> 6, fr = lane & 15, quad = lane >> 4;
    const int cp = u & 15, h = (u >> 4) & 7, b = u >> 7;
    unsigned char* ws = a.ws;
    const bf16_t* PB = (const bf16_t*)(ws + WS_PB); bf16_t* YM = (bf16_t*)(ws + WS_YMIX);
    const int c0 = 2 * cp, cq = c0 + (wave >> 2), qrow = (wave & 3) * 16 + fr;
    const size_t tq = (size_t)b * SEQ + cq * 64 + qrow;
    constexpr float LOG2E = 1.4426950408889634f;
    if (tid < 257) ((LAS float*)(lds + AT_BT))[tid] = a.in[I_ABIAS][h * 257 + tid] * LOG2E;
    bf16x8 qf[2];
    qf[0] = *(const bf16x8*)(PB + tq * NB + 512 + h * 64 + 8 * quad); qf[1] = *(const bf16x8*)(PB + tq * NB + 512 + h * 64 + 32 + 8 * quad);
    f32x4 O[4];
#pragma unroll
    for (int i = 0; i < 4; ++i) O[i] = (f32x4){0.f, 0.f, 0.f, 0.f};
    float m = -1e30f, l = 0.f;
    const int kfirst = c0 - 8 > 0 ? c0 - 8 : 0, klast = c0 + 1;
    const int kkey = tid >> 3, kdch = tid & 7;
    const int vkey = tid & 63, vdch = tid >> 6;
    const int vpos = (vkey & 32) + 8 * ((vkey >> 2) & 3) + 4 * ((vkey >> 4) & 1) + (vkey & 3);
    u32x4 gk, gv;
#define AT_GLD(kc) do { gk = *(const u32x4*)(PB + ((size_t)b * SEQ + (kc) * 64 + kkey) * NB + 1024 + h * 64 + kdch * 8); \
                        gv = *(const u32x4*)(PB + ((size_t)b * SEQ + (kc) * 64 + vkey) * NB + 1536 + h * 64 + vdch * 8); } while (0)
#define AT_SST(buf) do { *(LAS u32x4*)(lds + AT_KS + (buf) * 9216 + kkey * AT_PITCH + kdch * 16) = gk; \
        LAS unsigned short* vt_ = (LAS unsigned short*)(lds + AT_VT + (buf) * 9216) + (vdch * 8) * (AT_PITCH / 2) + vpos; \
        vt_[0 * 72] = (unsigned short)(gv.x & 0xffffu); vt_[1 * 72] = (unsigned short)(gv.x >> 16); vt_[2 * 72] = (unsigned short)(gv.y & 0xffffu); vt_[3 * 72] = (unsigned short)(gv.y >> 16); \
        vt_[4 * 72] = (unsigned short)(gv.z & 0xffffu); vt_[5 * 72] = (unsigned short)(gv.z >> 16); vt_[6 * 72] = (unsigned short)(gv.w & 0xffffu); vt_[7 * 72] = (unsigned short)(gv.w >> 16); } while (0)
    AT_GLD(kfirst); AT_SST(0);
    __syncthreads();
    for (int kc = kfirst; kc <= klast; ++kc) {
        const int buf = (kc - kfirst) & 1;
        if (kc < klast) AT_GLD(kc + 1);
        if (kc <= cq && kc >= cq - 8) {
            const LAS unsigned char* ks = lds + AT_KS + buf * 9216 + fr * AT_PITCH + quad * 16;
            const LAS unsigned char* vt = lds + AT_VT + buf * 9216 + fr * AT_PITCH + quad * 16;
            f32x4 sc[4];
#pragma unroll
            for (int kt = 0; kt < 4; ++kt) {
                sc[kt] = (f32x4){0.f, 0.f, 0.f, 0.f};
#pragma unroll
                for (int k2 = 0; k2 < 2; ++k2) { const bf16x8 kf = *(const LAS bf16x8*)(ks + kt * 16 * AT_PITCH + k2 * 64); sc[kt] = __builtin_amdgcn_mfma_f32_16x16x32_bf16(kf, qf[k2], sc[kt], 0, 0, 0); }
            }
            const int dch = cq - kc;
            const LAS float* bt = (const LAS float*)(lds + AT_BT);
            float mx = -1e30f;
            if (dch >= 3) {
                const float bc = bt[256];
#pragma unroll
                for (int kt = 0; kt < 4; ++kt)
#pragma unroll
                    for (int j = 0; j < 4; ++j) { sc[kt][j] = __builtin_fmaf(sc[kt][j], 0.125f * LOG2E, bc); mx = fmaxf(mx, sc[kt][j]); }
            } else {
                const int base = dch * 64 + qrow + 128 - 4 * quad;
#pragma unroll
                for (int kt = 0; kt < 4; ++kt)
#pragma unroll
                    for (int j = 0; j < 4; ++j) { int idx = base - kt * 16 - j; idx = idx > 256 ? 256 : idx; sc[kt][j] = __builtin_fmaf(sc[kt][j], 0.125f * LOG2E, bt[idx]); mx = fmaxf(mx, sc[kt][j]); }
            }
            mx = fmaxf(mx, __shfl_xor(mx, 16)); mx = fmaxf(mx, __shfl_xor(mx, 32));
            const float mn = fmaxf(m, mx), al = __builtin_amdgcn_exp2f(m - mn); m = mn;
            float ps = 0.f;
#pragma unroll
            for (int kt = 0; kt < 4; ++kt)
#pragma unroll
                for (int j = 0; j < 4; ++j) { sc[kt][j] = __builtin_amdgcn_exp2f(sc[kt][j] - mn); ps += sc[kt][j]; }
            l = l * al + ps;
#pragma unroll
            for (int i = 0; i < 4; ++i) O[i] = O[i] * al;
#pragma unroll
            for (int s2 = 0; s2 < 2; ++s2) {
                u32x4 pw; pw.x = pk2(sc[2 * s2][0], sc[2 * s2][1]); pw.y = pk2(sc[2 * s2][2], sc[2 * s2][3]); pw.z = pk2(sc[2 * s2 + 1][0], sc[2 * s2 + 1][1]); pw.w = pk2(sc[2 * s2 + 1][2], sc[2 * s2 + 1][3]);
                const bf16x8 pf = __builtin_bit_cast(bf16x8, pw);
#pragma unroll
                for (int dt = 0; dt < 4; ++dt) { const bf16x8 vf = *(const LAS bf16x8*)(vt + dt * 16 * AT_PITCH + s2 * 64); O[dt] = __builtin_amdgcn_mfma_f32_16x16x32_bf16(vf, pf, O[dt], 0, 0, 0); }
            }
        }
        if (kc < klast) AT_SST(buf ^ 1);
        __syncthreads();
    }
#undef AT_GLD
#undef AT_SST
    l += __shfl_xor(l, 16); l += __shfl_xor(l, 32);
    const float il = 1.0f / l;
#pragma unroll
    for (int dt = 0; dt < 4; ++dt) {
        const int dcol = h * 64 + dt * 16 + 4 * quad;
        const u32x2 g = *(const u32x2*)(PB + tq * NB + 2048 + dcol);
        const f32x4 o = O[dt] * il;
        u32x2 w; w.x = pk2(o[0] * siluf_(bflo(g.x)), o[1] * siluf_(bfhi(g.x))); w.y = pk2(o[2] * siluf_(bflo(g.y)), o[3] * siluf_(bfhi(g.y)));
        *(u32x2*)(YM + tq * 1024 + 512 + dcol) = w;
    }
}

__device__ __forceinline__ void phase_mix(const Args& a, LAS unsigned char* lds, bool do_scan = true, bool do_attn = true) {
    unsigned* ctr = (unsigned*)(a.ws + WS_CTR);
    if (do_scan) for (int u = blockIdx.x; u < BATCH * 8; u += gridDim.x) scan_unit_chunked(a, lds, u);
    LAS int* uw = (LAS int*)(lds + 40000);
    if (do_attn) for (;;) {
        __syncthreads();
        if (threadIdx.x == 0) *uw = (int)atomicAdd(ctr, 1u);
        __syncthreads();
        const int u = *uw;
        if (u >= BATCH * 8 * 16) break;
        attn_unit(a, lds, u);
    }
}

__device__ __forceinline__ void phase_sg_naive(const Args& a, unsigned char* ldsb) {
    const int tid = threadIdx.x;
    unsigned char* ws = a.ws;
    const bf16_t* P1 = (const bf16_t*)(ws + WS_P1); bf16_t* Y2 = (bf16_t*)(ws + WS_YMIX);
    const float* vsum = (const float*)(ws + WS_VSUM); const float* vsq = (const float*)(ws + WS_VSQ);
    float* vn = (float*)ldsb;
    const int c = tid & 127, i0 = tid >> 7;
    for (int u = blockIdx.x; u < BATCH * 16 * 8; u += gridDim.x) {
        const int g = u & 7, nb = (u >> 3) & 15, b = u >> 7;
        const int tbase = b * SEQ + nb * 128;
        const float lg = a.in[I_SGLNG][g * 128 + c], lb = a.in[I_SGLNB][g * 128 + c];
        for (int j = i0; j < 128; j += 4) {
            const int t = tbase + j; const float mean = vsum[t] * (1.0f / 1024.0f); const float var = vsq[t] * (1.0f / 1024.0f) - mean * mean;
            const float rstd = rsqrtf(fmaxf(var, 0.f) + LN_EPS);
            vn[j * 128 + c] = (bf2f(P1[(size_t)t * N3 + 1024 + g * 128 + c]) - mean) * rstd * lg + lb;
        }
        __syncthreads();
        const float* wg = a.in[I_SGW] + (size_t)g * 128 * 128; const float* sb = a.in[I_SGB] + g * 128;
        for (int i = i0; i < 128; i += 4) {
            const int jend = (i < 64) ? 64 : 128;
            float acc = 0.f;
            for (int j = 0; j < jend; ++j) acc += wg[i * 128 + j] * vn[j * 128 + c];
            const int t = tbase + i;
            const float uu = bf2f(P1[(size_t)t * N3 + g * 128 + c]), gt = bf2f(P1[(size_t)t * N3 + 2048 + g * 128 + c]);
            Y2[(size_t)t * 1024 + g * 128 + c] = f2bf(uu * (acc + sb[i]) * gt);
        }
        __syncthreads();
    }
}


__device__ __forceinline__ void phase_sg(const Args& a, LAS unsigned char* lds) {
    const int tid = threadIdx.x, lane = tid & 63, wave = tid >> 6, fr = lane & 15, quad = lane >> 4;
    unsigned char* ws = a.ws;
    const bf16_t* P1 = (const bf16_t*)(ws + WS_P1); bf16_t* Y2 = (bf16_t*)(ws + WS_YMIX); const bf16_t* SGW = (const bf16_t*)(ws + WS_SGW);
    const float* vsum = (const float*)(ws + WS_VSUM); const float* vsq = (const float*)(ws + WS_VSQ);
    constexpr int VPB = 272;
    const int sj = tid & 127, scc = tid >> 7;
    constexpr int NUN = BATCH * 16 * 8;
    const int per = (NUN + (int)gridDim.x - 1) / (int)gridDim.x;
    const int u0 = blockIdx.x * per, u1 = (u0 + per < NUN) ? u0 + per : NUN;
    for (int u = u0; u < u1; ++u) {
        const int g = u >> 8, b = (u >> 4) & 15, nb = u & 15;
        const int tbase = b * SEQ + nb * 128;
        {
            const int t = tbase + sj; const float mean = vsum[t] * (1.0f / 1024.0f); const float var = vsq[t] * (1.0f / 1024.0f) - mean * mean;
            const float rstd = rsqrtf(fmaxf(var, 0.f) + LN_EPS);
#pragma unroll
            for (int q = 0; q < 4; ++q) {
                const int c8 = (scc + 4 * q) * 8;
                const u32x4 w = *(const u32x4*)(P1 + (size_t)t * N3 + 1024 + g * 128 + c8);
                const f32x4 g0 = *(const f32x4*)(a.in[I_SGLNG] + g * 128 + c8), g1 = *(const f32x4*)(a.in[I_SGLNG] + g * 128 + c8 + 4);
                const f32x4 b0 = *(const f32x4*)(a.in[I_SGLNB] + g * 128 + c8), b1 = *(const f32x4*)(a.in[I_SGLNB] + g * 128 + c8 + 4);
                LAS unsigned short* vt = (LAS unsigned short*)lds + c8 * (VPB / 2) + sj;
                vt[0 * (VPB / 2)] = f2bf((bflo(w.x) - mean) * rstd * g0.x + b0.x); vt[1 * (VPB / 2)] = f2bf((bfhi(w.x) - mean) * rstd * g0.y + b0.y);
                vt[2 * (VPB / 2)] = f2bf((bflo(w.y) - mean) * rstd * g0.z + b0.z); vt[3 * (VPB / 2)] = f2bf((bfhi(w.y) - mean) * rstd * g0.w + b0.w);
                vt[4 * (VPB / 2)] = f2bf((bflo(w.z) - mean) * rstd * g1.x + b1.x); vt[5 * (VPB / 2)] = f2bf((bfhi(w.z) - mean) * rstd * g1.y + b1.y);
                vt[6 * (VPB / 2)] = f2bf((bflo(w.w) - mean) * rstd * g1.z + b1.z); vt[7 * (VPB / 2)] = f2bf((bfhi(w.w) - mean) * rstd * g1.w + b1.w);
            }
        }
        const int irow = 16 * wave + fr;
        bf16x8 wf[4];
#pragma unroll
        for (int ks = 0; ks < 4; ++ks) wf[ks] = *(const bf16x8*)(SGW + (size_t)(g * 128 + irow) * 128 + ks * 32 + 8 * quad);
        __syncthreads();
        f32x4 acc[8];
#pragma unroll
        for (int ct = 0; ct < 8; ++ct) {
            acc[ct] = (f32x4){0.f, 0.f, 0.f, 0.f};
#pragma unroll
            for (int ks = 0; ks < 4; ++ks) {
                if (ks < 2 || wave >= 4) { const bf16x8 vf = *(const LAS bf16x8*)(lds + (ct * 16 + fr) * VPB + ks * 64 + quad * 16); acc[ct] = __builtin_amdgcn_mfma_f32_16x16x32_bf16(vf, wf[ks], acc[ct], 0, 0, 0); }
            }
        }
        const size_t t = (size_t)tbase + irow; const float sbv = a.in[I_SGB][g * 128 + irow];
#pragma unroll
        for (int ct = 0; ct < 8; ++ct) {
            const int col = g * 128 + ct * 16 + 4 * quad;
            const u32x2 uu = *(const u32x2*)(P1 + t * N3 + col), gg = *(const u32x2*)(P1 + t * N3 + 2048 + col);
            u32x2 w; w.x = pk2(bflo(uu.x) * (acc[ct][0] + sbv) * bflo(gg.x), bfhi(uu.x) * (acc[ct][1] + sbv) * bfhi(gg.x));
            w.y = pk2(bflo(uu.y) * (acc[ct][2] + sbv) * bflo(gg.y), bfhi(uu.y) * (acc[ct][3] + sbv) * bfhi(gg.y));
            *(u32x2*)(Y2 + t * 1024 + col) = w;
        }
        __syncthreads();
    }
}

__device__ __forceinline__ void phase_final(const Args& a) {
    const int tid = threadIdx.x, lane = tid & 63, wave = tid >> 6;
    const float* rs2 = (const float*)(a.ws + WS_RS2); const float* fg = a.in[I_FG];
    const int gw = blockIdx.x * 8 + wave, NGW = gridDim.x * 8;
    f32x4 g4[4];
#pragma unroll
    for (int j = 0; j < 4; ++j) g4[j] = ((const f32x4*)fg)[lane + 64 * j];
    for (int m = gw; m < M; m += NGW) {
        const float rinv = rsqrtf(rs2[m] * (1.0f / DM) + RMS_EPS);
        f32x4* p = (f32x4*)(a.out + (size_t)m * DM) + lane;
#pragma unroll
        for (int j = 0; j < 4; ++j) { f32x4 v = p[64 * j]; v = v * rinv * g4[j]; p[64 * j] = v; }
    }
}

#define XB_TMO      128
#define XB_XCNT(j)  (256  + 64 * (j))
#define XB_XSUB(j)  (1280 + 64 * (j))
#define XB_XGEN(j)  (2304 + 64 * (j))
#define XB_TOP      3328
#define XB_TOPGEN   3392
#define XCD_BAR_WORDS 3456
#define XB_SPIN_CAP (1u << 18)

__device__ __forceinline__ unsigned xb_ld(unsigned* p)              { return __hip_atomic_load(p, __ATOMIC_RELAXED, __HIP_MEMORY_SCOPE_AGENT); }
__device__ __forceinline__ unsigned xb_add(unsigned* p, unsigned v) { return __hip_atomic_fetch_add(p, v, __ATOMIC_RELAXED, __HIP_MEMORY_SCOPE_AGENT); }
__device__ __forceinline__ unsigned xb_xcc_id() { return (unsigned)__builtin_amdgcn_s_getreg((3 << 11) | 20) & 0xFu; }
#define XB_SPIN(cond, bar) do { unsigned _sp = 0; while (cond) { __builtin_amdgcn_s_sleep(1); \
    if ((++_sp & 255u) == 0u) { if (xb_ld(&(bar)[XB_TMO])) break; if (_sp > XB_SPIN_CAP) { atomicAdd(&(bar)[XB_TMO], 1u); break; } } } } while (0)

struct XcdBarrier {
    unsigned* bar; unsigned x;
    volatile LAS unsigned* st;
};

__device__ __forceinline__ XcdBarrier xcd_barrier_post(unsigned* bar, volatile LAS unsigned* st) {
    XcdBarrier b; b.bar = bar; b.x = xb_xcc_id(); b.st = st;
    if (threadIdx.x == 0) (void)xb_add(&bar[XB_XCNT(b.x)], 1u);
    return b;
}
__device__ __forceinline__ void xcd_barrier_complete(unsigned* bar, unsigned x, unsigned& nloc, unsigned& nx) {
    const unsigned G = gridDim.x * gridDim.y * gridDim.z;
    unsigned sum, cnt, mine, sp = 0u;
    for (;;) {
        sum = 0u; cnt = 0u; mine = 0u;
#pragma unroll
        for (unsigned j = 0; j < 16; ++j) { const unsigned c = xb_ld(&bar[XB_XCNT(j)]); sum += c; cnt += (c > 0u) ? 1u : 0u; mine = (j == x) ? c : mine; }
        if (sum == G) break;
        __builtin_amdgcn_s_sleep(1);
        if ((++sp & 255u) == 0u) { if (xb_ld(&bar[XB_TMO])) break; if (sp > XB_SPIN_CAP) { atomicAdd(&bar[XB_TMO], 1u); break; } }
    }
    nloc = mine > 0u ? mine : 1u; nx = cnt > 0u ? cnt : 1u;
}

__device__ __forceinline__ void xcd_barrier(const XcdBarrier& b) {
    asm volatile("s_waitcnt vmcnt(0)" ::: "memory");
    __syncthreads();
    if (threadIdx.x == 0) {
        unsigned* bar = b.bar;
        __builtin_amdgcn_s_waitcnt(0);
        unsigned nloc = b.st[0], nx = b.st[1];
        if (nloc == 0u) { xcd_barrier_complete(bar, b.x, nloc, nx); b.st[0] = nloc; b.st[1] = nx; }
        const unsigned old = xb_add(&bar[XB_XSUB(b.x)], 1u);
        const unsigned gen = old / nloc;
        if (old + 1u == (gen + 1u) * nloc) {
            __builtin_amdgcn_fence(__ATOMIC_RELEASE, "agent");
            asm volatile("s_waitcnt vmcnt(0)" ::: "memory");
            const unsigned og = xb_add(&bar[XB_TOP], 1u);
            const unsigned tg = og / nx;
            if (og + 1u == (tg + 1u) * nx) xb_add(&bar[XB_TOPGEN], 1u);
            else XB_SPIN(xb_ld(&bar[XB_TOPGEN]) == tg, bar);
            __builtin_amdgcn_fence(__ATOMIC_ACQUIRE, "agent");
            xb_add(&bar[XB_XGEN(b.x)], 1u);
            asm volatile("s_waitcnt vmcnt(0)" ::: "memory");
        } else {
            XB_SPIN(xb_ld(&bar[XB_XGEN(b.x)]) == gen, bar);
            __builtin_amdgcn_fence(__ATOMIC_ACQUIRE, "agent");
            asm volatile("s_waitcnt vmcnt(0)" ::: "memory");
        }
    }
    __syncthreads();
}

template <int PHM> __global__ void __launch_bounds__(NTHR, 2) mega(Args a) {
    extern __shared__ __attribute__((aligned(16))) unsigned char lds[];
    unsigned char* ws = a.ws;
    const int lo = a.lo, hi = a.hi;
    volatile LAS unsigned* bst = (volatile LAS unsigned*)((LAS unsigned char*)lds + (LDS_BYTES - 64));
    if (threadIdx.x < 2) bst[threadIdx.x] = 0u;
    __syncthreads();
    XcdBarrier xbar = xcd_barrier_post((unsigned*)(ws + WS_BAR), bst);
    if (hi > 1000) cg::this_grid().sync();
#define IN(k) (((PHM >> (k)) & 1) && lo <= (k) && (k) < hi)
#if USE_XBAR
#define SEAM(k) do { if (IN(k) && IN((k) + 1)) { xcd_barrier(xbar); } } while (0)
#else
#define SEAM(k) do { if (IN(k) && IN((k) + 1)) { cg::this_grid().sync(); } } while (0)
#endif
    if (IN(0)) { phase_prologue(a, lds); }
    SEAM(0);
    if (IN(1)) { EpiG1 f{(const float*)(ws + WS_RS0), (bf16_t*)(ws + WS_PA), (bf16_t*)(ws + WS_PB)};
        gemm_any(lds, (const bf16_t*)(ws + WS_XN), (const bf16_t*)(ws + WS_W1T), M, N1, DM, f); }
    SEAM(1);
    if (IN(2)) { phase_prep(a, lds); }
    SEAM(2);
    #if PROBE & 1
    phase_prep(a, lds); cg::this_grid().sync();
#endif
#if USE_NAIVE_MIX
    if (IN(3)) { phase_scan_naive(a); phase_attn_naive(a); }
#else
    if (IN(3)) { phase_mix(a, (LAS unsigned char*)lds); }
#endif
    SEAM(3);
#if PROBE & 2
    phase_prep(a, lds); cg::this_grid().sync(); phase_mix(a, (LAS unsigned char*)lds); cg::this_grid().sync();
#endif
#if PROBE & 64
    phase_prep(a, lds); cg::this_grid().sync(); phase_mix(a, (LAS unsigned char*)lds, true, false); cg::this_grid().sync();
#endif
#if PROBE & 32
    if (blockIdx.x == 0 && threadIdx.x == 0) *(unsigned*)(ws + WS_CTR) = 0u;
    cg::this_grid().sync(); phase_mix(a, (LAS unsigned char*)lds, false); cg::this_grid().sync();
#endif
#if PROBE & 4
    phase_prologue(a, lds); cg::this_grid().sync();
#endif
#if PROBE & 16
    { EpiG1 f{(const float*)(ws + WS_RS0), (bf16_t*)(ws + WS_PA), (bf16_t*)(ws + WS_PB)};
        gemm_any(lds, (const bf16_t*)(ws + WS_XN), (const bf16_t*)(ws + WS_W1T), M, N1, DM, f); cg::this_grid().sync(); }
#endif
    if (IN(4)) { EpiG2 f{a.in[I_X], a.out, (bf16_t*)(ws + WS_XN), (float*)(ws + WS_RS1)};
        gemm_any(lds, (const bf16_t*)(ws + WS_YMIX), (const bf16_t*)(ws + WS_W2T), M, DM, DM, f); }
    SEAM(4);
#if PROBE & 128
    { EpiG2 f{a.in[I_X], a.out, (bf16_t*)(ws + WS_XN), (float*)(ws + 640 * 1024)};
        gemm_any(lds, (const bf16_t*)(ws + WS_YMIX), (const bf16_t*)(ws + WS_W2T), M, DM, DM, f); cg::this_grid().sync(); }
#endif
    if (IN(5)) { EpiG3 f{(const float*)(ws + WS_RS1), (bf16_t*)(ws + WS_P1), (float*)(ws + WS_VSUM), (float*)(ws + WS_VSQ)};
        gemm_any(lds, (const bf16_t*)(ws + WS_XN), (const bf16_t*)(ws + WS_W3T), M, N3, DM, f); }
    SEAM(5);
    if (IN(6)) { phase_sg(a, (LAS unsigned char*)lds); }
    SEAM(6);
#if PROBE & 8
    phase_sg(a, (LAS unsigned char*)lds); cg::this_grid().sync();
#endif
    if (IN(7)) { EpiG4 f{a.out, (float*)(ws + WS_RS2)};
        gemm_any(lds, (const bf16_t*)(ws + WS_YMIX), (const bf16_t*)(ws + WS_W4T), M, DM, DM, f); }
    SEAM(7);
#if PROBE & 256
    for (int i_ = 0; i_ < 8; ++i_) cg::this_grid().sync();
#endif
    if (IN(8)) { phase_final(a); }
#undef IN
#undef SEAM
}
constexpr int NPHASE = 9;
}
#if defined(__HIP_DEVICE_COMPILE__)
#pragma clang attribute pop
#endif

extern "C" void kernel_launch(void* const* d_in, const int* in_sizes, int n_in, void* d_out, int out_size, void* d_ws, size_t ws_size, hipStream_t stream) {
    using namespace mk;
    static int grid = 0;
    if (grid == 0) {
        if (n_in != 22 || out_size != M * DM || ws_size < WS_END) { fprintf(stderr, "kernel_launch: unexpected shapes (n_in %d out %d ws %zu)\n", n_in, out_size, ws_size); grid = -1; return; }
        int dev = 0, cus = 0, per_cu = 0;
        (void)hipGetDevice(&dev); (void)hipDeviceGetAttribute(&cus, hipDeviceAttributeMultiprocessorCount, dev);
#if N_LAUNCH_MODE == 1
        if (hipFuncSetAttribute((const void*)mega<0x1ff>, hipFuncAttributeMaxDynamicSharedMemorySize, LDS_BYTES) != hipSuccess) { fprintf(stderr, "kernel_launch: hipFuncSetAttribute failed\n"); grid = -1; return; }
        if (hipOccupancyMaxActiveBlocksPerMultiprocessor(&per_cu, (const void*)mega<0x1ff>, NTHR, LDS_BYTES) != hipSuccess || per_cu < 1) { fprintf(stderr, "kernel_launch: occupancy query says %d\n", per_cu); per_cu = 1; }
#else
        if (hipFuncSetAttribute((const void*)mega<0x1f7>, hipFuncAttributeMaxDynamicSharedMemorySize, LDS_BYTES) != hipSuccess || hipFuncSetAttribute((const void*)mega<0x008>, hipFuncAttributeMaxDynamicSharedMemorySize, LDS_BYTES) != hipSuccess) { fprintf(stderr, "kernel_launch: hipFuncSetAttribute failed\n"); grid = -1; return; }
#endif
        (void)hipGetLastError();
        grid = cus * 1;
        if (grid <= 0) grid = 256;
    }
    if (grid < 0) return;
    Args a{};
    for (int i = 0; i < 22; ++i) a.in[i] = (const float*)d_in[i];
    a.out = (float*)d_out; a.ws = (unsigned char*)d_ws;
    if (hipMemsetAsync((char*)d_ws + WS_BAR, 0, 16384, stream) != hipSuccess) { fprintf(stderr, "kernel_launch: hipMemsetAsync failed\n"); return; }
#if N_LAUNCH_MODE == 2
    {
        void* args[] = {&a};
        a.lo = 0; a.hi = 3;
        hipError_t e = hipLaunchCooperativeKernel((const void*)mega<0x1f7>, dim3(grid), dim3(NTHR), args, LDS_BYTES, stream);
        if (e != hipSuccess) fprintf(stderr, "kernel_launch: cooperative launch A failed: %s (grid %d)\n", hipGetErrorString(e), grid);
        a.lo = 3; a.hi = 4;
        hipLaunchKernelGGL(mega<0x008>, dim3(grid), dim3(NTHR), LDS_BYTES, stream, a);
        a.lo = 4; a.hi = NPHASE;
        e = hipLaunchCooperativeKernel((const void*)mega<0x1f7>, dim3(grid), dim3(NTHR), args, LDS_BYTES, stream);
        if (e != hipSuccess) fprintf(stderr, "kernel_launch: cooperative launch B failed: %s (grid %d)\n", hipGetErrorString(e), grid);
    }
#elif N_LAUNCH_MODE == 1
    a.lo = 0; a.hi = NPHASE;
    void* args[] = {&a};
    hipError_t e = hipLaunchCooperativeKernel((const void*)mega<0x1ff>, dim3(grid), dim3(NTHR), args, LDS_BYTES, stream);
    if (e != hipSuccess) fprintf(stderr, "kernel_launch: cooperative launch failed: %s (grid %d)\n", hipGetErrorString(e), grid);
#else
    for (int ph = 0; ph < NPHASE; ++ph) {
        a.lo = ph; a.hi = ph + 1;
        if (ph == 3) hipLaunchKernelGGL(mega<0x008>, dim3(grid), dim3(NTHR), LDS_BYTES, stream, a);
        else hipLaunchKernelGGL(mega<0x1f7>, dim3(grid), dim3(NTHR), LDS_BYTES, stream, a);
    }
#endif
}
```

Baseline: 1.396 ms.

## Prefetch and double-buffer loads in prep, scan, attention and spatial-gating phases

New measurement: 1.232 ms. 1.13x faster.

```diff
diff --git a/kernel.hip b/kernel.hip
--- a/kernel.hip
+++ b/kernel.hip
@@ -23,6 +23,24 @@
 #endif
 #ifndef USE_XBAR
 #define USE_XBAR 1
+#endif
+#ifndef PROBE_REP0
+#define PROBE_REP0 0
+#define PROBE_REP1 0
+#define PROBE_REP2 0
+#define PROBE_REP3 0
+#endif
+#ifndef SCAN_PREFETCH
+#define SCAN_PREFETCH 1
+#endif
+#ifndef PROBE_LOOPS
+#define PROBE_LOOPS 0
+#endif
+#ifndef PROBE_MIXMODE
+#define PROBE_MIXMODE 0
+#endif
+#ifndef PROBE_PHASE
+#define PROBE_PHASE 3
 #endif
 namespace pg8 {
 #define PG8_LAS __attribute__((address_space(3)))
@@ -245,13 +263,14 @@
     const float* in[22];
     float* out; unsigned char* ws;
     int lo, hi;
+    int rep[4];
 };
 enum { I_X = 0, I_NORMG, I_WINE, I_SHMU, I_W0, I_W2, I_A0, I_A2, I_KK, I_KA, I_RK, I_LNXG, I_LNXB, I_ABIAS, I_WOUTE, I_WINO, I_SGLNG, I_SGLNB, I_SGW, I_SGB, I_WOUTO, I_FG };
 
-__device__ __forceinline__ unsigned short f2bf(float f) { unsigned u = __float_as_uint(f); return (unsigned short)((u + 0x7fffu + ((u >> 16) & 1u)) >> 16); }
 __device__ __forceinline__ float bf2f(unsigned short h) { return __uint_as_float((unsigned)h << 16); }
 typedef __bf16 bf2_t __attribute__((ext_vector_type(2)));
 __device__ __forceinline__ unsigned pk2(float lo, float hi) { const f32x2 v = {lo, hi}; const bf2_t b = __builtin_convertvector(v, bf2_t); return __builtin_bit_cast(unsigned, b); }
+__device__ __forceinline__ unsigned short f2bf(float f) { return (unsigned short)(pk2(f, 0.f) & 0xffffu); }
 __device__ __forceinline__ float bflo(unsigned w) { return __uint_as_float(w << 16); }
 __device__ __forceinline__ float bfhi(unsigned w) { return __uint_as_float(w & 0xffff0000u); }
 __device__ __forceinline__ float wave_sum(float v) {
@@ -259,7 +278,7 @@
     for (int o = 1; o < 64; o <<= 1) v += __shfl_xor(v, o);
     return v;
 }
-__device__ __forceinline__ float sigmoidf_(float x) { return 1.0f / (1.0f + __expf(-x)); }
+__device__ __forceinline__ float sigmoidf_(float x) { return __builtin_amdgcn_rcpf(1.0f + __expf(-x)); }
 __device__ __forceinline__ float siluf_(float x) { return x * sigmoidf_(x); }
 __device__ __forceinline__ float gelu_tanh(float x) { const float y = 0.7978845608028654f * (x + 0.044715f * x * x * x); return x * sigmoidf_(2.0f * y); }
 
@@ -450,6 +469,7 @@
     const unsigned u = __float_as_uint(x);
     return (__uint_as_float(__builtin_amdgcn_readlane(u, 0)) + __uint_as_float(__builtin_amdgcn_readlane(u, 16))) + (__uint_as_float(__builtin_amdgcn_readlane(u, 32)) + __uint_as_float(__builtin_amdgcn_readlane(u, 48)));
 }
+__device__ __forceinline__ void lds_barrier() { asm volatile("s_waitcnt lgkmcnt(0)" ::: "memory"); __builtin_amdgcn_s_barrier(); asm volatile("" ::: "memory"); }
 __device__ __forceinline__ unsigned char* rec_base(const Args& a, int u) {
     if (u < 80) return (unsigned char*)a.out + (size_t)u * 128 * RSZ;
     if (u < 118) return a.ws + WS_XN + (size_t)(u - 80) * 128 * RSZ;
@@ -479,18 +499,27 @@
             for (int ks = 0; ks < 2; ++ks) wf[mat][mt][ks] = *(const pbf16x8*)(LW + (size_t)(mat * 512 + wave * 64 + mt * 16 + fr) * 64 + ks * 32 + 8 * quad);
     const int stok = tid >> 5, sj4 = (tid & 31) * 4;
     const f32x4 smu = *(const f32x4*)(mu + 1536 + sj4);
+    u32x2 spw, sqw;
+#define PREP_SLOAD(uu) do { const int t_ = (uu) * 16 + stok; spw = *(const u32x2*)(PA + (size_t)t_ * NA + 1536 + sj4); sqw = spw; if ((t_ % SEQ) != 0) sqw = *(const u32x2*)(PA + (size_t)(t_ - 1) * NA + 1536 + sj4); } while (0)
+    if ((int)blockIdx.x < M / 16) PREP_SLOAD(blockIdx.x);
     for (int u = blockIdx.x; u < M / 16; u += gridDim.x) {
         const int t0 = u * 16;
+        unsigned short gr[17], gk[17], gv[17];
+        { const bool first0 = (t0 % SEQ) == 0;
+          gr[0] = 0; gk[0] = 0; gv[0] = 0;
+          if (!first0) { const bf16_t* q = PA + (size_t)(t0 - 1) * NA; gr[0] = q[c]; gk[0] = q[512 + c]; gv[0] = q[1024 + c]; }
+#pragma unroll
+          for (int i = 0; i < 16; ++i) { const bf16_t* p = PA + (size_t)(t0 + i) * NA; gr[i + 1] = p[c]; gk[i + 1] = p[512 + c]; gv[i + 1] = p[1024 + c]; } }
         {   const int t = t0 + stok; const bool first = (t % SEQ) == 0;
-            const u32x2 pw = *(const u32x2*)(PA + (size_t)t * NA + 1536 + sj4);
-            u32x2 qw = pw; if (!first) qw = *(const u32x2*)(PA + (size_t)(t - 1) * NA + 1536 + sj4);
+            const u32x2 pw = spw, qw = sqw;
             float x0 = bflo(pw.x), x1 = bfhi(pw.x), x2 = bflo(pw.y), x3 = bfhi(pw.y);
             const float y0 = first ? 0.f : bflo(qw.x), y1 = first ? 0.f : bfhi(qw.x), y2 = first ? 0.f : bflo(qw.y), y3 = first ? 0.f : bfhi(qw.y);
             x0 += (y0 - x0) * smu.x; x1 += (y1 - x1) * smu.y; x2 += (y2 - x2) * smu.z; x3 += (y3 - x3) * smu.w;
             if (sj4 < 64) { x0 = 1.0f - 2.0f / (__expf(2.0f * x0) + 1.0f); x1 = 1.0f - 2.0f / (__expf(2.0f * x1) + 1.0f); x2 = 1.0f - 2.0f / (__expf(2.0f * x2) + 1.0f); x3 = 1.0f - 2.0f / (__expf(2.0f * x3) + 1.0f); }
             u32x2 o; o.x = pk2(x0, x1); o.y = pk2(x2, x3);
             *(LAS u32x2*)(lds + stok * XPB + sj4 * 2) = o; }
-        __syncthreads();
+        if (u + (int)gridDim.x < M / 16) PREP_SLOAD(u + gridDim.x);
+        lds_barrier();
 #pragma unroll
         for (int mat = 0; mat < 2; ++mat)
 #pragma unroll
@@ -500,18 +529,15 @@
                 for (int ks = 0; ks < 2; ++ks) { const pbf16x8 xf = *(const LAS pbf16x8*)(lds + fr * XPB + (mat * 64 + ks * 32 + 8 * quad) * 2); acc = __builtin_amdgcn_mfma_f32_16x16x32_bf16(wf[mat][mt][ks], xf, acc, 0, 0, 0); }
                 *(LAS f32x4*)(lds + RES_OFF + ((mat * 16 + fr) * 512 + wave * 64 + mt * 16 + 4 * quad) * 4) = acc;
             }
-        __syncthreads();
-        float rp, kp_, vp;
-        { const bool first = (t0 % SEQ) == 0; const bf16_t* q = PA + (size_t)(t0 - 1) * NA;
-          rp = first ? 0.f : bf2f(q[c]); kp_ = first ? 0.f : bf2f(q[512 + c]); vp = first ? 0.f : bf2f(q[1024 + c]); }
+        lds_barrier();
+        float rp = bf2f(gr[0]), kp_ = bf2f(gk[0]), vp = bf2f(gv[0]);
         unsigned char* rec = rec_base(a, (t0 / SEQ) * 8 + wave) + (size_t)((t0 % SEQ) / 16) * RSZ;
         LAS unsigned char* hb = lds + HAT_OFF + wave * 9216;
         float Pprev = 1.0f;
-#pragma unroll 4
+#pragma unroll
         for (int i = 0; i < 16; ++i) {
             const int t = t0 + i;
-            const bf16_t* p = PA + (size_t)t * NA;
-            const float rc = bf2f(p[c]), kc = bf2f(p[512 + c]), vc = bf2f(p[1024 + c]);
+            const float rc = bf2f(gr[i + 1]), kc = bf2f(gk[i + 1]), vc = bf2f(gv[i + 1]);
             const float r = rc + (rp - rc) * mur, k = kc + (kp_ - kc) * muk, v = vc + (vp - vc) * muv;
             rp = rc; kp_ = kc; vp = vc;
             const float z = *(const LAS float*)(lds + RES_OFF + (i * 512 + c) * 4) + w0;
@@ -768,6 +794,14 @@
     o.Vb = *(const u32x2*)(rec + 8192 + nt * 512 + lane * 8);
     o.Acka = *(const u32x2*)(rec + 10240 + lane * 8); o.Ackr = *(const u32x2*)(rec + 10752 + lane * 8); o.Aminv = *(const u32x2*)(rec + 11264 + lane * 8); o.Acbr = *(const u32x2*)(rec + 11776 + lane * 8);
 }
+__device__ __forceinline__ void ch_load_lds(ChOps& o, const LAS unsigned char* rec, int nt, int lane, int quad) {
+#pragma unroll
+    for (int ks = 0; ks < 2; ++ks) { o.Aa[ks] = *(const LAS u32x4*)(rec + ks * 1024 + lane * 16); o.Ar[ks] = *(const LAS u32x4*)(rec + 2048 + ks * 1024 + lane * 16); }
+    o.Vb = *(const LAS u32x2*)(rec + 8192 + nt * 512 + lane * 8);
+    o.Acka = *(const LAS u32x2*)(rec + 10240 + lane * 8); o.Ackr = *(const LAS u32x2*)(rec + 10752 + lane * 8); o.Aminv = *(const LAS u32x2*)(rec + 11264 + lane * 8); o.Acbr = *(const LAS u32x2*)(rec + 11776 + lane * 8);
+#pragma unroll
+    for (int mt = 0; mt < 4; ++mt) { o.Abk[mt] = *(const LAS u32x4*)(rec + 4096 + mt * 1024 + lane * 16); o.P[mt] = *(const LAS f32x4*)(rec + 12288 + (16 * mt + 4 * quad) * 4); }
+}
 __device__ __forceinline__ bf16x8 asbf(u32x4 v) { return __builtin_bit_cast(bf16x8, v); }
 __device__ __forceinline__ void scan_unit_chunked(const Args& a, LAS unsigned char* lds, int u) {
     const int tid = threadIdx.x, lane = tid & 63, wave = tid >> 6, fr = lane & 15, quad = lane >> 4;
@@ -777,15 +811,20 @@
     const bf16_t* PB = (const bf16_t*)(ws + WS_PB);
     const unsigned char* recs = rec_base(a, u);
     LAS float* YY = (LAS float*)lds;
+    constexpr int REC_OFF = 16384, GRPB = 4 * RSZ, NPIECE = GRPB / 16;
     const int etok = tid >> 3, er8 = (tid & 7) * 8;
     const f32x4 lg0 = *(const f32x4*)(a.in[I_LNXG] + h * 64 + er8), lg1 = *(const f32x4*)(a.in[I_LNXG] + h * 64 + er8 + 4);
     const f32x4 lb0 = *(const f32x4*)(a.in[I_LNXB] + h * 64 + er8), lb1 = *(const f32x4*)(a.in[I_LNXB] + h * 64 + er8 + 4);
     f32x4 S[4];
 #pragma unroll
     for (int mt = 0; mt < 4; ++mt) S[mt] = (f32x4){0.f, 0.f, 0.f, 0.f};
-    ChOps cur;
-    if (wave < 4) ch_load(cur, recs, wave, lane, quad);
+#define SC_LDGROUP(gidx, bufi) do { const unsigned char* src_ = recs + (size_t)(gidx) * GRPB; LAS unsigned char* dst_ = lds + REC_OFF + (bufi) * GRPB; u32x4 tmp_[13]; \
+        _Pragma("unroll") for (int k_ = 0; k_ < 13; ++k_) { const int idx_ = (tid - 256) + 256 * k_; if (idx_ < NPIECE) tmp_[k_] = *(const u32x4*)(src_ + (size_t)idx_ * 16); } \
+        _Pragma("unroll") for (int k_ = 0; k_ < 13; ++k_) { const int idx_ = (tid - 256) + 256 * k_; if (idx_ < NPIECE) *(LAS u32x4*)(dst_ + idx_ * 16) = tmp_[k_]; } } while (0)
+    if (wave >= 4) SC_LDGROUP(0, 0);
+    __syncthreads();
     for (int g = 0; g < SEQ / 64; ++g) {
+        const int buf = g & 1;
         const size_t tokE = (size_t)b * SEQ + g * 64 + etok;
         const u32x4 ev = *(const u32x4*)(VR + tokE * 512 + h * 64 + er8);
         const u32x4 eg = *(const u32x4*)(PB + tokE * NB + h * 64 + er8);
@@ -793,9 +832,8 @@
         if (wave < 4) {
 #pragma unroll
             for (int cc = 0; cc < 4; ++cc) {
-                const int cidx = g * 4 + cc;
-                ChOps nxt;
-                ch_load(nxt, recs + (size_t)(cidx + 1 < SEQ / 16 ? cidx + 1 : cidx) * RSZ, wave, lane, quad);
+                ChOps cur;
+                ch_load_lds(cur, lds + REC_OFF + buf * GRPB + cc * RSZ, wave, lane, quad);
                 u32x4 sb[2];
 #pragma unroll
                 for (int ks = 0; ks < 2; ++ks) { sb[ks].x = pk2(S[2 * ks][0], S[2 * ks][1]); sb[ks].y = pk2(S[2 * ks][2], S[2 * ks][3]);
@@ -814,8 +852,9 @@
                 for (int mt = 0; mt < 4; ++mt) { S[mt] = __builtin_amdgcn_mfma_f32_16x16x32_bf16(asbf(cur.Abk[mt]), asbf(svb), S[mt], 0, 0, 0); S[mt] = S[mt] * cur.P[mt]; }
 #pragma unroll
                 for (int jj = 0; jj < 4; ++jj) YY[(cc * 16 + 4 * quad + jj) * 64 + 16 * wave + fr] = y[jj];
-                cur = nxt;
-            }
+            }
+        } else if (g + 1 < SEQ / 64) {
+            SC_LDGROUP(g + 1, buf ^ 1);
         }
         __syncthreads();
         {
@@ -833,7 +872,9 @@
         }
         __syncthreads();
     }
-}
+#undef SC_LDGROUP
+}
+
 
 constexpr int AT_KS = 0, AT_VT = 18432, AT_BT = 36864, AT_PITCH = 144;
 __device__ __forceinline__ void attn_unit(const Args& a, LAS unsigned char* lds, int u) {
@@ -855,18 +896,20 @@
     const int kkey = tid >> 3, kdch = tid & 7;
     const int vkey = tid & 63, vdch = tid >> 6;
     const int vpos = (vkey & 32) + 8 * ((vkey >> 2) & 3) + 4 * ((vkey >> 4) & 1) + (vkey & 3);
-    u32x4 gk, gv;
-#define AT_GLD(kc) do { gk = *(const u32x4*)(PB + ((size_t)b * SEQ + (kc) * 64 + kkey) * NB + 1024 + h * 64 + kdch * 8); \
-                        gv = *(const u32x4*)(PB + ((size_t)b * SEQ + (kc) * 64 + vkey) * NB + 1536 + h * 64 + vdch * 8); } while (0)
-#define AT_SST(buf) do { *(LAS u32x4*)(lds + AT_KS + (buf) * 9216 + kkey * AT_PITCH + kdch * 16) = gk; \
+    u32x4 gk, gv, gk1, gv1, gk2, gv2;
+#define AT_GLD(kc, K_, V_) do { if ((kc) <= klast) { K_ = *(const u32x4*)(PB + ((size_t)b * SEQ + (kc) * 64 + kkey) * NB + 1024 + h * 64 + kdch * 8); \
+                        V_ = *(const u32x4*)(PB + ((size_t)b * SEQ + (kc) * 64 + vkey) * NB + 1536 + h * 64 + vdch * 8); } } while (0)
+#define AT_SST(buf, gk, gv) do { *(LAS u32x4*)(lds + AT_KS + (buf) * 9216 + kkey * AT_PITCH + kdch * 16) = gk; \
         LAS unsigned short* vt_ = (LAS unsigned short*)(lds + AT_VT + (buf) * 9216) + (vdch * 8) * (AT_PITCH / 2) + vpos; \
         vt_[0 * 72] = (unsigned short)(gv.x & 0xffffu); vt_[1 * 72] = (unsigned short)(gv.x >> 16); vt_[2 * 72] = (unsigned short)(gv.y & 0xffffu); vt_[3 * 72] = (unsigned short)(gv.y >> 16); \
         vt_[4 * 72] = (unsigned short)(gv.z & 0xffffu); vt_[5 * 72] = (unsigned short)(gv.z >> 16); vt_[6 * 72] = (unsigned short)(gv.w & 0xffffu); vt_[7 * 72] = (unsigned short)(gv.w >> 16); } while (0)
-    AT_GLD(kfirst); AT_SST(0);
-    __syncthreads();
+    gk = gv = gk1 = gv1 = gk2 = gv2 = (u32x4){0u, 0u, 0u, 0u};
+    AT_GLD(kfirst, gk2, gv2); AT_GLD(kfirst + 1, gk, gv); AT_GLD(kfirst + 2, gk1, gv1);
+    AT_SST(0, gk2, gv2);
+    lds_barrier();
     for (int kc = kfirst; kc <= klast; ++kc) {
         const int buf = (kc - kfirst) & 1;
-        if (kc < klast) AT_GLD(kc + 1);
+        AT_GLD(kc + 3, gk2, gv2);
         if (kc <= cq && kc >= cq - 8) {
             const LAS unsigned char* ks = lds + AT_KS + buf * 9216 + fr * AT_PITCH + quad * 16;
             const LAS unsigned char* vt = lds + AT_VT + buf * 9216 + fr * AT_PITCH + quad * 16;
@@ -911,8 +954,9 @@
                 for (int dt = 0; dt < 4; ++dt) { const bf16x8 vf = *(const LAS bf16x8*)(vt + dt * 16 * AT_PITCH + s2 * 64); O[dt] = __builtin_amdgcn_mfma_f32_16x16x32_bf16(vf, pf, O[dt], 0, 0, 0); }
             }
         }
-        if (kc < klast) AT_SST(buf ^ 1);
-        __syncthreads();
+        if (kc < klast) AT_SST(buf ^ 1, gk, gv);
+        gk = gk1; gv = gv1; gk1 = gk2; gv1 = gv2;
+        lds_barrier();
     }
 #undef AT_GLD
 #undef AT_SST
@@ -973,60 +1017,80 @@
 }
 
 
-__device__ __forceinline__ void phase_sg(const Args& a, LAS unsigned char* lds) {
+__device__ __forceinline__ void phase_sg(const Args& a, LAS unsigned char* lds, int variant = 0) {
     const int tid = threadIdx.x, lane = tid & 63, wave = tid >> 6, fr = lane & 15, quad = lane >> 4;
     unsigned char* ws = a.ws;
     const bf16_t* P1 = (const bf16_t*)(ws + WS_P1); bf16_t* Y2 = (bf16_t*)(ws + WS_YMIX); const bf16_t* SGW = (const bf16_t*)(ws + WS_SGW);
     const float* vsum = (const float*)(ws + WS_VSUM); const float* vsq = (const float*)(ws + WS_VSQ);
     constexpr int VPB = 272;
-    const int sj = tid & 127, scc = tid >> 7;
     constexpr int NUN = BATCH * 16 * 8;
     const int per = (NUN + (int)gridDim.x - 1) / (int)gridDim.x;
     const int u0 = blockIdx.x * per, u1 = (u0 + per < NUN) ? u0 + per : NUN;
+    u32x4 vw[4]; float vmean[4], vrstd[4];
+    const int lpc = tid & 15, lrb = tid >> 4;
+#define SG_VLOAD(uu_) do { const int g_ = (uu_) >> 8, tb_ = (((uu_) >> 4) & 15) * SEQ + ((uu_) & 15) * 128; \
+        _Pragma("unroll") for (int q_ = 0; q_ < 4; ++q_) { const int t_ = tb_ + lrb + 32 * q_; \
+            const float m_ = vsum[t_] * (1.0f / 1024.0f); const float var_ = vsq[t_] * (1.0f / 1024.0f) - m_ * m_; vmean[q_] = m_; vrstd[q_] = rsqrtf(fmaxf(var_, 0.f) + LN_EPS); \
+            vw[q_] = *(const u32x4*)(P1 + (size_t)t_ * N3 + 1024 + g_ * 128 + lpc * 8); } } while (0)
+    if (u0 < u1) SG_VLOAD(u0);
     for (int u = u0; u < u1; ++u) {
         const int g = u >> 8, b = (u >> 4) & 15, nb = u & 15;
         const int tbase = b * SEQ + nb * 128;
-        {
-            const int t = tbase + sj; const float mean = vsum[t] * (1.0f / 1024.0f); const float var = vsq[t] * (1.0f / 1024.0f) - mean * mean;
-            const float rstd = rsqrtf(fmaxf(var, 0.f) + LN_EPS);
+        const int irow = 16 * wave + fr;
+        const int epc = tid & 15, erb = tid >> 4;
+        u32x4 uu[4], gg[4];
+#pragma unroll
+        for (int q = 0; q < 4; ++q) { const size_t te = (size_t)tbase + erb + 32 * q; uu[q] = *(const u32x4*)(P1 + te * N3 + g * 128 + epc * 8); gg[q] = *(const u32x4*)(P1 + te * N3 + 2048 + g * 128 + epc * 8); }
+        bf16x8 wf[4];
+#pragma unroll
+        for (int ks = 0; ks < 4; ++ks) wf[ks] = *(const bf16x8*)(SGW + (size_t)(g * 128 + irow) * 128 + ks * 32 + 8 * quad);
+        if (variant != 2) {
+            const int c8 = lpc * 8;
+            const f32x4 g0 = *(const f32x4*)(a.in[I_SGLNG] + g * 128 + c8), g1 = *(const f32x4*)(a.in[I_SGLNG] + g * 128 + c8 + 4);
+            const f32x4 b0 = *(const f32x4*)(a.in[I_SGLNB] + g * 128 + c8), b1 = *(const f32x4*)(a.in[I_SGLNB] + g * 128 + c8 + 4);
 #pragma unroll
             for (int q = 0; q < 4; ++q) {
-                const int c8 = (scc + 4 * q) * 8;
-                const u32x4 w = *(const u32x4*)(P1 + (size_t)t * N3 + 1024 + g * 128 + c8);
-                const f32x4 g0 = *(const f32x4*)(a.in[I_SGLNG] + g * 128 + c8), g1 = *(const f32x4*)(a.in[I_SGLNG] + g * 128 + c8 + 4);
-                const f32x4 b0 = *(const f32x4*)(a.in[I_SGLNB] + g * 128 + c8), b1 = *(const f32x4*)(a.in[I_SGLNB] + g * 128 + c8 + 4);
-                LAS unsigned short* vt = (LAS unsigned short*)lds + c8 * (VPB / 2) + sj;
+                const int j = lrb + 32 * q; const float mean = vmean[q], rstd = vrstd[q];
+                const u32x4 w = vw[q];
+                LAS unsigned short* vt = (LAS unsigned short*)(lds + c8 * VPB + (((j >> 3) ^ lpc) * 16) + (j & 7) * 2);
                 vt[0 * (VPB / 2)] = f2bf((bflo(w.x) - mean) * rstd * g0.x + b0.x); vt[1 * (VPB / 2)] = f2bf((bfhi(w.x) - mean) * rstd * g0.y + b0.y);
                 vt[2 * (VPB / 2)] = f2bf((bflo(w.y) - mean) * rstd * g0.z + b0.z); vt[3 * (VPB / 2)] = f2bf((bfhi(w.y) - mean) * rstd * g0.w + b0.w);
                 vt[4 * (VPB / 2)] = f2bf((bflo(w.z) - mean) * rstd * g1.x + b1.x); vt[5 * (VPB / 2)] = f2bf((bfhi(w.z) - mean) * rstd * g1.y + b1.y);
                 vt[6 * (VPB / 2)] = f2bf((bflo(w.w) - mean) * rstd * g1.z + b1.z); vt[7 * (VPB / 2)] = f2bf((bfhi(w.w) - mean) * rstd * g1.w + b1.w);
             }
         }
-        const int irow = 16 * wave + fr;
-        bf16x8 wf[4];
-#pragma unroll
-        for (int ks = 0; ks < 4; ++ks) wf[ks] = *(const bf16x8*)(SGW + (size_t)(g * 128 + irow) * 128 + ks * 32 + 8 * quad);
-        __syncthreads();
+        if (u + 1 < u1) SG_VLOAD(u + 1);
+        lds_barrier();
+        if (variant == 1) { lds_barrier(); continue; }
         f32x4 acc[8];
 #pragma unroll
         for (int ct = 0; ct < 8; ++ct) {
             acc[ct] = (f32x4){0.f, 0.f, 0.f, 0.f};
 #pragma unroll
             for (int ks = 0; ks < 4; ++ks) {
-                if (ks < 2 || wave >= 4) { const bf16x8 vf = *(const LAS bf16x8*)(lds + (ct * 16 + fr) * VPB + ks * 64 + quad * 16); acc[ct] = __builtin_amdgcn_mfma_f32_16x16x32_bf16(vf, wf[ks], acc[ct], 0, 0, 0); }
-            }
-        }
-        const size_t t = (size_t)tbase + irow; const float sbv = a.in[I_SGB][g * 128 + irow];
-#pragma unroll
-        for (int ct = 0; ct < 8; ++ct) {
-            const int col = g * 128 + ct * 16 + 4 * quad;
-            const u32x2 uu = *(const u32x2*)(P1 + t * N3 + col), gg = *(const u32x2*)(P1 + t * N3 + 2048 + col);
-            u32x2 w; w.x = pk2(bflo(uu.x) * (acc[ct][0] + sbv) * bflo(gg.x), bfhi(uu.x) * (acc[ct][1] + sbv) * bfhi(gg.x));
-            w.y = pk2(bflo(uu.y) * (acc[ct][2] + sbv) * bflo(gg.y), bfhi(uu.y) * (acc[ct][3] + sbv) * bfhi(gg.y));
-            *(u32x2*)(Y2 + t * 1024 + col) = w;
-        }
-        __syncthreads();
-    }
+                if (ks < 2 || wave >= 4) { const bf16x8 vf = *(const LAS bf16x8*)(lds + (ct * 16 + fr) * VPB + (((ks * 4 + quad) ^ (ct * 2 + (fr >> 3))) * 16)); acc[ct] = __builtin_amdgcn_mfma_f32_16x16x32_bf16(vf, wf[ks], acc[ct], 0, 0, 0); }
+            }
+        }
+        {
+            LAS float* ot = (LAS float*)(lds + 36864);
+#pragma unroll
+            for (int ct = 0; ct < 8; ++ct) *(LAS f32x4*)(ot + irow * 132 + ct * 16 + 4 * quad) = acc[ct];
+            lds_barrier();
+#pragma unroll
+            for (int q = 0; q < 4; ++q) {
+                const int i = erb + 32 * q; const size_t te = (size_t)tbase + i; const float sbv = a.in[I_SGB][g * 128 + i];
+                const f32x4 s0 = *(const LAS f32x4*)(ot + i * 132 + epc * 8), s1 = *(const LAS f32x4*)(ot + i * 132 + epc * 8 + 4);
+                u32x4 w;
+                w.x = pk2(bflo(uu[q].x) * (s0[0] + sbv) * bflo(gg[q].x), bfhi(uu[q].x) * (s0[1] + sbv) * bfhi(gg[q].x));
+                w.y = pk2(bflo(uu[q].y) * (s0[2] + sbv) * bflo(gg[q].y), bfhi(uu[q].y) * (s0[3] + sbv) * bfhi(gg[q].y));
+                w.z = pk2(bflo(uu[q].z) * (s1[0] + sbv) * bflo(gg[q].z), bfhi(uu[q].z) * (s1[1] + sbv) * bfhi(gg[q].z));
+                w.w = pk2(bflo(uu[q].w) * (s1[2] + sbv) * bflo(gg[q].w), bfhi(uu[q].w) * (s1[3] + sbv) * bfhi(gg[q].w));
+                *(u32x4*)(Y2 + te * 1024 + g * 128 + epc * 8) = w;
+            }
+        }
+        lds_barrier();
+    }
+#undef SG_VLOAD
 }
 
 __device__ __forceinline__ void phase_final(const Args& a) {
@@ -1122,17 +1186,22 @@
     XcdBarrier xbar = xcd_barrier_post((unsigned*)(ws + WS_BAR), bst);
     if (hi > 1000) cg::this_grid().sync();
 #define IN(k) (((PHM >> (k)) & 1) && lo <= (k) && (k) < hi)
+#if PROBE_LOOPS
+#define REPS(i) a.rep[i]
+#else
+#define REPS(i) 0
+#endif
 #if USE_XBAR
 #define SEAM(k) do { if (IN(k) && IN((k) + 1)) { xcd_barrier(xbar); } } while (0)
 #else
 #define SEAM(k) do { if (IN(k) && IN((k) + 1)) { cg::this_grid().sync(); } } while (0)
 #endif
-    if (IN(0)) { phase_prologue(a, lds); }
+    if (IN(0)) for (int r_ = 0; r_ <= REPS(0); ++r_) { phase_prologue(a, lds); if (r_ < REPS(0)) xcd_barrier(xbar); }
     SEAM(0);
     if (IN(1)) { EpiG1 f{(const float*)(ws + WS_RS0), (bf16_t*)(ws + WS_PA), (bf16_t*)(ws + WS_PB)};
         gemm_any(lds, (const bf16_t*)(ws + WS_XN), (const bf16_t*)(ws + WS_W1T), M, N1, DM, f); }
     SEAM(1);
-    if (IN(2)) { phase_prep(a, lds); }
+    if (IN(2)) for (int r_ = 0; r_ <= REPS(1); ++r_) { phase_prep(a, lds); if (r_ < REPS(1)) xcd_barrier(xbar); }
     SEAM(2);
     #if PROBE & 1
     phase_prep(a, lds); cg::this_grid().sync();
@@ -1140,7 +1209,7 @@
 #if USE_NAIVE_MIX
     if (IN(3)) { phase_scan_naive(a); phase_attn_naive(a); }
 #else
-    if (IN(3)) { phase_mix(a, (LAS unsigned char*)lds); }
+    if (IN(3)) for (int r_ = 0; r_ <= REPS(2); ++r_) { phase_mix(a, (LAS unsigned char*)lds, a.rep[0] != 2, a.rep[0] != 1); if (r_ < REPS(2)) { xcd_barrier(xbar); if (blockIdx.x == 0 && threadIdx.x == 0) *(unsigned*)(ws + WS_CTR) = 0u; xcd_barrier(xbar); } }
 #endif
     SEAM(3);
 #if PROBE & 2
@@ -1170,7 +1239,7 @@
     if (IN(5)) { EpiG3 f{(const float*)(ws + WS_RS1), (bf16_t*)(ws + WS_P1), (float*)(ws + WS_VSUM), (float*)(ws + WS_VSQ)};
         gemm_any(lds, (const bf16_t*)(ws + WS_XN), (const bf16_t*)(ws + WS_W3T), M, N3, DM, f); }
     SEAM(5);
-    if (IN(6)) { phase_sg(a, (LAS unsigned char*)lds); }
+    if (IN(6)) for (int r_ = 0; r_ <= REPS(3); ++r_) { phase_sg(a, (LAS unsigned char*)lds, (PROBE_LOOPS || N_LAUNCH_MODE == 3) ? a.rep[0] : 0); if (r_ < REPS(3)) xcd_barrier(xbar); }
     SEAM(6);
 #if PROBE & 8
     phase_sg(a, (LAS unsigned char*)lds); cg::this_grid().sync();
@@ -1198,7 +1267,7 @@
         if (n_in != 22 || out_size != M * DM || ws_size < WS_END) { fprintf(stderr, "kernel_launch: unexpected shapes (n_in %d out %d ws %zu)\n", n_in, out_size, ws_size); grid = -1; return; }
         int dev = 0, cus = 0, per_cu = 0;
         (void)hipGetDevice(&dev); (void)hipDeviceGetAttribute(&cus, hipDeviceAttributeMultiprocessorCount, dev);
-#if N_LAUNCH_MODE == 1
+#if N_LAUNCH_MODE == 1 || N_LAUNCH_MODE == 3
         if (hipFuncSetAttribute((const void*)mega<0x1ff>, hipFuncAttributeMaxDynamicSharedMemorySize, LDS_BYTES) != hipSuccess) { fprintf(stderr, "kernel_launch: hipFuncSetAttribute failed\n"); grid = -1; return; }
         if (hipOccupancyMaxActiveBlocksPerMultiprocessor(&per_cu, (const void*)mega<0x1ff>, NTHR, LDS_BYTES) != hipSuccess || per_cu < 1) { fprintf(stderr, "kernel_launch: occupancy query says %d\n", per_cu); per_cu = 1; }
 #else
@@ -1212,8 +1281,28 @@
     Args a{};
     for (int i = 0; i < 22; ++i) a.in[i] = (const float*)d_in[i];
     a.out = (float*)d_out; a.ws = (unsigned char*)d_ws;
+    a.rep[0] = PROBE_REP0; a.rep[1] = PROBE_REP1; a.rep[2] = PROBE_REP2; a.rep[3] = PROBE_REP3;
     if (hipMemsetAsync((char*)d_ws + WS_BAR, 0, 16384, stream) != hipSuccess) { fprintf(stderr, "kernel_launch: hipMemsetAsync failed\n"); return; }
-#if N_LAUNCH_MODE == 2
+#if N_LAUNCH_MODE == 3
+    {
+        constexpr int P = PROBE_PHASE; constexpr int MLO = (1 << P) - 1, MP = 1 << P, MHI = 0x1ff & ~((1 << (P + 1)) - 1);
+        void* args[] = {&a};
+        (void)hipFuncSetAttribute((const void*)mega<MP>, hipFuncAttributeMaxDynamicSharedMemorySize, LDS_BYTES);
+        (void)hipFuncSetAttribute((const void*)mega<MHI>, hipFuncAttributeMaxDynamicSharedMemorySize, LDS_BYTES);
+        if (P > 0) { (void)hipFuncSetAttribute((const void*)mega<MLO>, hipFuncAttributeMaxDynamicSharedMemorySize, LDS_BYTES);
+            a.lo = 0; a.hi = P; (void)hipLaunchCooperativeKernel((const void*)mega<MLO>, dim3(grid), dim3(NTHR), args, LDS_BYTES, stream); }
+        for (int r = 0; r <= PROBE_REP2; ++r) {
+            a.lo = P; a.hi = P + 1; a.rep[0] = (r == PROBE_REP2) ? 0 : PROBE_MIXMODE;
+            (void)hipMemsetAsync((char*)d_ws + WS_CTR, 0, 4, stream);
+            (void)hipMemsetAsync((char*)d_ws + WS_BAR, 0, 16384, stream);
+            hipLaunchKernelGGL(mega<MP>, dim3(grid), dim3(NTHR), LDS_BYTES, stream, a);
+        }
+        a.rep[0] = 0;
+        (void)hipMemsetAsync((char*)d_ws + WS_BAR, 0, 16384, stream);
+        a.lo = P + 1; a.hi = NPHASE;
+        (void)hipLaunchCooperativeKernel((const void*)mega<MHI>, dim3(grid), dim3(NTHR), args, LDS_BYTES, stream);
+    }
+#elif N_LAUNCH_MODE == 2
     {
         void* args[] = {&a};
         a.lo = 0; a.hi = 3;
```
